# Kernel tuning notes

Hardware: AMD Instinct MI355X
Metric: run time of the kernel (lower is better)

Reference implementation:

```python
"""Hybrid chunk-causal streaming encoder block.

Inputs:  x (BATCH, SEQ, D_MODEL) float32; positions (BATCH, SEQ) int32 absolute stream frame indices.
Per layer l:
  h   = RMSNorm(x)
  cols = h @ W_in   (one combined input projection, columns partitioned among MLA, GLA and branch gates)
  y_A = multi-head latent attention (low-rank q / kv latents, decoupled rotary key), block-causal over CHUNK-frame chunks
  y_B = gated linear attention (low-rank data-dependent decay), chunk-level forward recurrence
  x   = x + W_out( sigmoid(c_A) * (y_A W_A) + sigmoid(c_B) * (y_B W_B) )
  x   = x + PEER(RMSNorm(x))   product-key retrieval over PEER_NKEYS**2 single-neuron experts
Output: RMSNorm_final(x), shape (BATCH, SEQ, D_MODEL).
"""
import jax
import jax.numpy as jnp
from jax import lax
import numpy as np

D_MODEL = 1024
BATCH = 2
SEQ = 8192
DEPTH = 1

CHUNK = 64
Q_BLOCK = 128
EPS = 1e-6
ROPE_THETA = 10000.0

MLA_HEADS = 8
MLA_Q_RANK = 384
MLA_KV_RANK = 256
MLA_NOPE = 64
MLA_ROPE = 32
MLA_V = 64

GLA_HEADS = 4
GLA_DK = 64
GLA_DV = 128
GLA_GATE_RANK = 16
GLA_TAU = 16.0

N_BRANCH = 2

PEER_HEADS = 8
PEER_NKEYS = 128
PEER_HALF = 128
PEER_TOPK = 16
PEER_BLOCK = 128
PEER_EXPERTS = PEER_NKEYS * PEER_NKEYS

IN_SIZES = (MLA_Q_RANK, MLA_KV_RANK, MLA_ROPE, GLA_HEADS * GLA_DK, GLA_HEADS * GLA_DK, GLA_HEADS * GLA_DV, GLA_GATE_RANK, GLA_HEADS * GLA_DV, N_BRANCH * D_MODEL)
IN_WIDTH = sum(IN_SIZES)


def _split_points():
    return [int(s) for s in np.cumsum(IN_SIZES)[:-1]]


def rms_norm(x, g):
    xf = x.astype(jnp.float32)
    y = xf * lax.rsqrt(jnp.mean(xf * xf, axis=-1, keepdims=True) + EPS)
    return (y * g.astype(jnp.float32)).astype(x.dtype)


def apply_rope(x, positions):
    half = x.shape[-1] // 2
    inv_freq = ROPE_THETA ** (-jnp.arange(half, dtype=jnp.float32) / half)
    ang = positions.astype(jnp.float32)[:, :, None, None] * inv_freq
    cos, sin = jnp.cos(ang), jnp.sin(ang)
    xf = x.astype(jnp.float32)
    x1, x2 = xf[..., :half], xf[..., half:]
    return jnp.concatenate([x1 * cos - x2 * sin, x2 * cos + x1 * sin], axis=-1).astype(x.dtype)


def mla_attention(q_lat, kv_lat, k_rope, positions, g_q, w_qb, g_kv, w_kvb):
    B, S, _ = q_lat.shape
    H = MLA_HEADS
    dqk = MLA_NOPE + MLA_ROPE
    q = (rms_norm(q_lat, g_q) @ w_qb).reshape(B, S, H, dqk)
    q = jnp.concatenate([q[..., :MLA_NOPE], apply_rope(q[..., MLA_NOPE:], positions)], axis=-1)
    kv = (rms_norm(kv_lat, g_kv) @ w_kvb).reshape(B, S, H, MLA_NOPE + MLA_V)
    k_nope, v = kv[..., :MLA_NOPE], kv[..., MLA_NOPE:]
    k_pe = apply_rope(k_rope[:, :, None, :], positions)
    k = jnp.concatenate([k_nope, jnp.broadcast_to(k_pe, (B, S, H, MLA_ROPE))], axis=-1)
    scale = dqk ** -0.5
    nb = S // Q_BLOCK
    qb = q.reshape(B, nb, Q_BLOCK, H, dqk).transpose(1, 0, 2, 3, 4)
    key_chunk = jnp.arange(S) // CHUNK

    def block(args):
        qi, i = args
        q_chunk = (i * Q_BLOCK + jnp.arange(Q_BLOCK)) // CHUNK
        s = jnp.einsum('bqhd,bkhd->bhqk', qi, k, preferred_element_type=jnp.float32) * scale
        mask = key_chunk[None, :] <= q_chunk[:, None]
        s = jnp.where(mask[None, None], s, -1e30)
        p = jax.nn.softmax(s, axis=-1)
        return jnp.einsum('bhqk,bkhd->bqhd', p.astype(v.dtype), v)

    out = lax.map(block, (qb, jnp.arange(nb)))
    return out.transpose(1, 0, 2, 3, 4).reshape(B, S, H * MLA_V)


def gla_mixer(q, k, v, gate_lr, out_gate, w_a2, b_a2, g_gn):
    B, S, _ = q.shape
    H, dk, dv = GLA_HEADS, GLA_DK, GLA_DV
    nc = S // CHUNK
    f32 = jnp.float32
    qc = q.astype(f32).reshape(B, nc, CHUNK, H, dk) * (dk ** -0.5)
    kc = k.astype(f32).reshape(B, nc, CHUNK, H, dk)
    vc = v.astype(f32).reshape(B, nc, CHUNK, H, dv)
    log_a = jax.nn.log_sigmoid((gate_lr @ w_a2 + b_a2).astype(f32)) / GLA_TAU
    log_a = log_a.reshape(B, nc, CHUNK, H, dk)
    cum = jnp.cumsum(log_a, axis=2)
    cum_last = cum[:, :, -1]
    k_dec = kc * jnp.exp(cum_last[:, :, None] - cum)
    d_state = jnp.einsum('bclhk,bclhv->bchkv', k_dec, vc)
    chunk_decay = jnp.exp(cum_last)

    def step(state, inp):
        dec, ds = inp
        new = dec[..., None] * state + ds
        return new, new

    s0 = jnp.zeros((B, H, dk, dv), f32)
    _, states = lax.scan(step, s0, (chunk_decay.transpose(1, 0, 2, 3), d_state.transpose(1, 0, 2, 3, 4)))
    o = jnp.einsum('bclhk,cbhkv->bclhv', qc, states)
    o = o * lax.rsqrt(jnp.mean(o * o, axis=-1, keepdims=True) + EPS) * g_gn.astype(f32)
    o = o.reshape(B, S, H * dv) * jax.nn.silu(out_gate.astype(f32))
    return o.astype(q.dtype)


def peer_ffn(h, w_q, sub_keys, u_tab, v_tab):
    B, S, D = h.shape
    T = B * S
    PH, K = PEER_HEADS, PEER_TOPK
    hf = h.reshape(T, D)
    q = (hf @ w_q).reshape(T, PH, 2, PEER_HALF)
    scores = jnp.einsum('thpd,hpnd->thpn', q, sub_keys, preferred_element_type=jnp.float32)
    s, idx = lax.top_k(scores, K)
    cand = (s[:, :, 0, :, None] + s[:, :, 1, None, :]).reshape(T, PH, K * K)
    cand_idx = (idx[:, :, 0, :, None] * PEER_NKEYS + idx[:, :, 1, None, :]).reshape(T, PH, K * K)
    best, pos = lax.top_k(cand, K)
    expert = jnp.take_along_axis(cand_idx, pos, axis=-1)
    gate = jax.nn.softmax(best, axis=-1)
    nb = T // PEER_BLOCK

    def block(args):
        xb, eb, gb = args
        u = jnp.take(u_tab, eb, axis=0)
        a = jax.nn.gelu(jnp.einsum('td,thkd->thk', xb, u, preferred_element_type=jnp.float32), approximate=False)
        c = (a * gb).astype(h.dtype)
        return jnp.einsum('thk,thkd->td', c, jnp.take(v_tab, eb, axis=0))

    y = lax.map(block, (hf.reshape(nb, PEER_BLOCK, D), expert.reshape(nb, PEER_BLOCK, PH, K), gate.reshape(nb, PEER_BLOCK, PH, K)))
    return y.reshape(B, S, D)


def setup_inputs(seed: int = 0) -> dict:
    key = jax.random.key(seed)
    ks = jax.random.split(key, 24)
    L, D = DEPTH, D_MODEL
    f32 = jnp.float32

    def nrm(k, shape, fan_in):
        return jax.random.normal(k, shape, f32) * (fan_in ** -0.5)

    def gain(k, shape):
        return 1.0 + 0.01 * jax.random.normal(k, shape, f32)

    x = jax.random.normal(ks[0], (BATCH, SEQ, D), f32)
    offset = jax.random.randint(ks[1], (BATCH, 1), 0, 4096, dtype=jnp.int32)
    positions = offset + jnp.arange(SEQ, dtype=jnp.int32)[None, :]
    return {
        'x': x,
        'positions': positions,
        'g_mix': gain(ks[2], (L, D)),
        'w_in': nrm(ks[3], (L, D, IN_WIDTH), D),
        'g_q_lat': gain(ks[4], (L, MLA_Q_RANK)),
        'w_qb': nrm(ks[5], (L, MLA_Q_RANK, MLA_HEADS * (MLA_NOPE + MLA_ROPE)), MLA_Q_RANK),
        'g_kv_lat': gain(ks[6], (L, MLA_KV_RANK)),
        'w_kvb': nrm(ks[7], (L, MLA_KV_RANK, MLA_HEADS * (MLA_NOPE + MLA_V)), MLA_KV_RANK),
        'w_a2': nrm(ks[8], (L, GLA_GATE_RANK, GLA_HEADS * GLA_DK), GLA_GATE_RANK),
        'b_a2': 0.1 * jax.random.normal(ks[9], (L, GLA_HEADS * GLA_DK), f32),
        'g_gla': gain(ks[10], (L, GLA_HEADS, GLA_DV)),
        'w_branch_a': nrm(ks[11], (L, MLA_HEADS * MLA_V, D), MLA_HEADS * MLA_V),
        'w_branch_b': nrm(ks[12], (L, GLA_HEADS * GLA_DV, D), GLA_HEADS * GLA_DV),
        'w_out': nrm(ks[13], (L, D, D), D),
        'g_ffn': gain(ks[14], (L, D)),
        'w_peer_q': nrm(ks[15], (L, D, PEER_HEADS * 2 * PEER_HALF), D),
        'peer_sub_keys': nrm(ks[16], (L, PEER_HEADS, 2, PEER_NKEYS, PEER_HALF), PEER_HALF),
        'peer_u': nrm(ks[17], (L, PEER_EXPERTS, D), D),
        'peer_v': nrm(ks[18], (L, PEER_EXPERTS, D), PEER_HEADS * PEER_TOPK),
        'g_final': gain(ks[19], (D,)),
    }


def reference(x, positions, g_mix, w_in, g_q_lat, w_qb, g_kv_lat, w_kvb, w_a2, b_a2, g_gla, w_branch_a, w_branch_b, w_out, g_ffn, w_peer_q, peer_sub_keys, peer_u, peer_v, g_final):
    B, S, D = x.shape
    pts = _split_points()
    for l in range(DEPTH):
        h = rms_norm(x, g_mix[l])
        proj = h @ w_in[l]
        q_lat, kv_lat, k_rope, gq, gk, gv, g_lr, g_out, br = jnp.split(proj, pts, axis=-1)
        y_a = mla_attention(q_lat, kv_lat, k_rope, positions, g_q_lat[l], w_qb[l], g_kv_lat[l], w_kvb[l])
        y_b = gla_mixer(gq, gk, gv, g_lr, g_out, w_a2[l], b_a2[l], g_gla[l])
        gates = jax.nn.sigmoid(br.astype(jnp.float32)).reshape(B, S, N_BRANCH, D)
        merged = gates[:, :, 0] * (y_a @ w_branch_a[l]) + gates[:, :, 1] * (y_b @ w_branch_b[l])
        x = x + merged.astype(x.dtype) @ w_out[l]
        x = x + peer_ffn(rms_norm(x, g_ffn[l]), w_peer_q[l], peer_sub_keys[l], peer_u[l], peer_v[l])
    return rms_norm(x, g_final)
```

## Files before the change

kernel.hip:

```cpp
#include <hip/hip_runtime.h>
#include <cstdio>
#include <cstdint>
#include <cstring>
#include <math.h>

#ifndef MK_N_LAUNCHES
#define MK_N_LAUNCHES 1
#endif
constexpr int N_PHASES = 13;

typedef unsigned short bf16_t;
constexpr int SEQ = 8192, DM = 1024, M_ = 16384, NCH = 128;
constexpr float EPS = 1e-6f;
constexpr int PB_LD = 2816, PA_LD = 1536;
constexpr int PB_BR = 0, PB_GOUT = 2048, PB_GQ = 2560;
constexpr int PA_GV = 0, PA_GK = 512, PA_QLAT = 768, PA_KVLAT = 1152, PA_KROPE = 1408, PA_GLR = 1440;
constexpr int NPROJ = 4352;
constexpr float CQ = 0.10206207261596577f * 1.4426950408889634f;

constexpr size_t MiB = 1u << 20;
constexpr size_t WS_CTL = 0, CTL_ZERO_BYTES = 256 * 1024;
constexpr size_t WS_SSQ = 1 * MiB, WS_SSKV = WS_SSQ + 65536, WS_SSX1 = WS_SSKV + 65536, WS_SS2 = WS_SSX1 + 65536, WS_C128 = WS_SS2 + 65536  , WS_CB = 136 * MiB  , WS_ZP = 56 * MiB  , WS_COS = 2 * MiB, WS_SIN = 3 * MiB;
constexpr size_t WS_DECAY = 1 * MiB + 512 * 1024;
constexpr size_t WS_WIN = 4 * MiB, WS_WQB = 13 * MiB, WS_WKVB = 14 * MiB, WS_WA = 15 * MiB, WS_WB = 16 * MiB, WS_WOUT = 17 * MiB, WS_WPQ = 19 * MiB, WS_KEYS = 23 * MiB;
constexpr size_t WS_PROJB = 24 * MiB, WS_PROJA = 112 * MiB, WS_XN = 160 * MiB, WS_Q = 160 * MiB, WS_K = 184 * MiB, WS_V = 208 * MiB, WS_DST = 224 * MiB;
constexpr size_t WS_YA = 112 * MiB, WS_YB = 128 * MiB, WS_MERGED = 160 * MiB, WS_X1B = 24 * MiB, WS_QP = 56 * MiB, WS_EIDX = 120 * MiB, WS_EGATE = 128 * MiB;
constexpr size_t WS_KPE = 208 * MiB  , WS_UT = 224 * MiB, WS_VT = 240 * MiB, WS_SU = 1 * MiB + 768 * 1024, WS_SV = WS_SU + 65536;
constexpr size_t WS_END = 256 * MiB;

#define GAS __attribute__((address_space(1)))
#define LAS __attribute__((address_space(3)))
typedef float f32x4 __attribute__((ext_vector_type(4)));
typedef unsigned u32x4 __attribute__((ext_vector_type(4)));
typedef unsigned u32x2 __attribute__((ext_vector_type(2)));

__device__ __forceinline__ float bf2f(bf16_t h) { return __uint_as_float(((unsigned)h) << 16); }
__device__ __forceinline__ unsigned f2bf_u(float f) { unsigned u = __float_as_uint(f); return (u + 0x7fffu + ((u >> 16) & 1u)) >> 16; }
__device__ __forceinline__ bf16_t f2bf(float f) { return (bf16_t)f2bf_u(f); }
__device__ __forceinline__ unsigned pk2(float lo, float hi) { return f2bf_u(lo) | (f2bf_u(hi) << 16); }
__device__ __forceinline__ float wave_sum(float v) {
#pragma unroll
    for (int o = 1; o < 64; o <<= 1) v += __shfl_xor(v, o);
    return v;
}
__device__ __forceinline__ float sigmoidf_(float x) { return 1.f / (1.f + __expf(-x)); }

namespace pg8 {
#define PG8_LAS __attribute__((address_space(3)))
typedef short bf16x8 __attribute__((ext_vector_type(8)));
constexpr int BM = 256, BK = 64, HALF = 128, HTB = HALF * BK * 2, STAGE_BYTES = 8 * HTB, NXCD = 8, WGM = 8;
__host__ __device__ __forceinline__ int lds_byte(int r, int c) { const int st = (r >> 4) * 2 + (c >> 5), rr = r & 15, cc = c & 31, ob = rr * 64 + cc * 2; return st * 1024 + (ob ^ (((ob >> 9) & 1) << 5)); }
__host__ __device__ __forceinline__ void stage_rc(int b, int& R, int& C) { const int st = b / 1024, sb = b % 1024, swz = sb ^ (((sb >> 9) & 1) << 5); R = (st >> 1) * 16 + swz / 64; C = (st & 1) * 32 + (swz % 64) / 2; }
__host__ __device__ __forceinline__ int perm32(int rho) { const int n = rho >> 4, i = rho & 15; return 8 * (i >> 2) + 4 * n + (i & 3); }

struct Unit { int pm, pn, sub; const char* A; const char* B; };
struct Gemm { const bf16_t* A; const bf16_t* Bt; const bf16_t* A2; const bf16_t* Bt2; int lda, ldb, M, N, K, chain; };
struct StaticOrder {
    int nM, nN, nwg, G, c, chain; const char *A, *B, *A2, *B2; size_t tsA, tsB;
    __device__ __forceinline__ void init(const Gemm& g, int G_, int c_) { nM = g.M / BM; nN = g.N / BM; nwg = nM * nN; G = G_; c = c_; chain = g.chain; A = (const char*)g.A; B = (const char*)g.Bt; A2 = (const char*)g.A2; B2 = (const char*)g.Bt2;
        tsA = (size_t)BM * g.lda * 2; tsB = (size_t)BM * g.ldb * 2; }
    int pair_mode = 0;
    __device__ __forceinline__ bool next(int i, Unit& u) const {
        if (pair_mode) { const int item = c + (i >> 1) * G; if (item >= nwg / 2) return false; u.pm = 2 * (item >> 3) + (i & 1); u.pn = item & 7; u.sub = 0; u.A = A + (size_t)u.pm * tsA; u.B = B + (size_t)u.pn * tsB; return true; }
        const int r = (chain == 2) ? (i >> 1) : i, sub = (chain == 2) ? (i & 1) : 0;
        const long L = (long)r * G + c; if (L >= nwg) return false;
        int wgid = (int)L; { const int q = nwg / NXCD, rr = nwg % NXCD, xcd = wgid % NXCD, off = wgid / NXCD; wgid = (xcd < rr ? xcd * (q + 1) : rr * (q + 1) + (xcd - rr) * q) + off; }
        const int nig = WGM * nN, gid = wgid / nig, fm = gid * WGM, gsz = (nM - fm) < WGM ? (nM - fm) : WGM;
        u.pm = fm + ((wgid % nig) % gsz); u.pn = (wgid % nig) / gsz; u.sub = sub;
        u.A = (sub ? A2 : A) + (size_t)u.pm * tsA; u.B = (sub ? B2 : B) + (size_t)u.pn * tsB; return true;
    }
};
__device__ __forceinline__ unsigned cvt_pk_bf16(float lo, float hi) { unsigned r; asm volatile("v_cvt_pk_bf16_f32 %0, %1, %2" : "=v"(r) : "v"(lo), "v"(hi)); return r; }

typedef f32x4 AccT[2][2][4][2];
template <class Epi, class Sched, bool ALIGN_EPI>
__device__ __forceinline__ void gemm_phase(PG8_LAS unsigned char* lds, const Gemm g, const Sched& S, const Epi& E) {
    const int tid = threadIdx.x, wid = __builtin_amdgcn_readfirstlane(tid >> 6), lane = tid & 63, wr = wid >> 2, wc = wid & 3, fr = lane & 15, fq = lane >> 4;
    const int K = g.K, nt = K / BK;
    unsigned voffA[2], voffB[2];
#pragma unroll
    for (int i = 0; i < 2; ++i) { int R, C; stage_rc(tid * 16 + i * 8192, R, C); const int Rb = Epi::PERM ? ((R & ~31) + perm32(R & 31)) : R;
        voffA[i] = (unsigned)(R * g.lda + C) * 2u; voffB[i] = (unsigned)(Rb * g.ldb + C) * 2u; }
    const size_t kstep = (size_t)(BK * 2);
    const size_t hsA = (size_t)HALF * g.lda * 2, hsB = (size_t)HALF * g.ldb * 2;
    const unsigned ldsw = (unsigned)wid * 1024u;
    const int aoff = lds_byte(wr * 64 + fr, fq * 8), boff = lds_byte(wc * 32 + fr, fq * 8);
#define PG8_SA(b, h) (((b) * 2 + (h)) * HTB)
#define PG8_SB(b, h) ((4 + (b) * 2 + (h)) * HTB)
#define PG8_STAGE(bufoff, gbase, voff) do { _Pragma("unroll") for (int _i = 0; _i < 2; ++_i) \
        __builtin_amdgcn_global_load_lds((const unsigned*)((const char*)(gbase) + (voff)[_i]), (PG8_LAS unsigned*)(lds + (bufoff) + ldsw + _i * 8192), 16, 0, 0); } while (0)
#define PG8_LDA(dst, b, h) do { _Pragma("unroll") for (int m = 0; m < 4; ++m) _Pragma("unroll") for (int k = 0; k < 2; ++k) dst[m][k] = *(const PG8_LAS bf16x8*)(lds + PG8_SA(b, h) + aoff + m * 2048 + k * 1024); } while (0)
#define PG8_LDB(dst, b, h) do { _Pragma("unroll") for (int n = 0; n < 2; ++n) _Pragma("unroll") for (int k = 0; k < 2; ++k) dst[n][k] = *(const PG8_LAS bf16x8*)(lds + PG8_SB(b, h) + boff + n * 2048 + k * 1024); } while (0)
#define PG8_MMA(ai, bj, At, Bt) do { __builtin_amdgcn_s_setprio(1); _Pragma("unroll") for (int m = 0; m < 4; ++m) _Pragma("unroll") for (int n = 0; n < 2; ++n) _Pragma("unroll") for (int k = 0; k < 2; ++k) \
        acc[ai][bj][m][n] = __builtin_amdgcn_mfma_f32_16x16x32_bf16(Bt[n][k], At[m][k], acc[ai][bj][m][n], 0, 0, 0); __builtin_amdgcn_s_setprio(0); } while (0)
#define PG8_WAIT_V(n) asm volatile("s_waitcnt vmcnt(" #n ")" ::: "memory")
#define PG8_WAIT_L(n) asm volatile("s_waitcnt lgkmcnt(" #n ")" ::: "memory")
#define PG8_BAR __builtin_amdgcn_s_barrier()
#define PG8_SCHED __builtin_amdgcn_sched_barrier(0)
    Unit cur, nxt; int ui = 0;
    if (!S.next(0, cur)) return;
    f32x4 acc[2][2][4][2];
#pragma unroll
    for (int a = 0; a < 2; ++a)
#pragma unroll
        for (int b = 0; b < 2; ++b)
#pragma unroll
            for (int m = 0; m < 4; ++m)
#pragma unroll
                for (int n = 0; n < 2; ++n) acc[a][b][m][n] = (f32x4){0.f, 0.f, 0.f, 0.f};
    bf16x8 At[4][2], B0[2][2], B1[2][2];
    const char* cA = cur.A; const char* cB = cur.B;
    PG8_STAGE(PG8_SB(0, 0), cB, voffB); PG8_STAGE(PG8_SB(0, 1), cB + hsB, voffB); PG8_STAGE(PG8_SA(0, 0), cA, voffA); PG8_STAGE(PG8_SA(0, 1), cA + hsA, voffA);
    if (wr == 1) PG8_BAR;
    PG8_WAIT_V(2); PG8_BAR;
    PG8_STAGE(PG8_SB(1, 0), cB + kstep, voffB); PG8_STAGE(PG8_SA(1, 0), cA + kstep, voffA); PG8_STAGE(PG8_SB(1, 1), cB + hsB + kstep, voffB);
    PG8_WAIT_V(6); PG8_BAR;
    for (;;) {
        const bool has_next = S.next(ui + 1, nxt);
        const char* nA = has_next ? nxt.A : cA; const char* nB = has_next ? nxt.B : cB;
        for (int t = 0; t < nt; t += 2) {
            const bool last = (t == nt - 2);
            const char* a1 = cA + (size_t)(t + 1) * kstep;
            const char* a2 = last ? nA : cA + (size_t)(t + 2) * kstep; const char* b2 = last ? nB : cB + (size_t)(t + 2) * kstep;
            const char* a3 = a2 + kstep; const char* b3 = b2 + kstep;
            PG8_LDB(B0, 0, 0); PG8_LDB(B1, 0, 1); PG8_SCHED; PG8_LDA(At, 0, 0); PG8_STAGE(PG8_SA(1, 1), a1 + hsA, voffA);
            PG8_WAIT_V(8); PG8_WAIT_L(0); PG8_BAR; PG8_MMA(0, 0, At, B0); PG8_MMA(0, 1, At, B1); PG8_BAR; PG8_SCHED;
            PG8_LDA(At, 0, 1); PG8_STAGE(PG8_SB(0, 0), b2, voffB); PG8_STAGE(PG8_SB(0, 1), b2 + hsB, voffB); PG8_STAGE(PG8_SA(0, 0), a2, voffA);
            PG8_WAIT_V(8); PG8_WAIT_L(0); PG8_BAR; PG8_MMA(1, 0, At, B0); PG8_MMA(1, 1, At, B1); PG8_BAR; PG8_SCHED;
            PG8_LDB(B0, 1, 0); PG8_LDB(B1, 1, 1); PG8_SCHED; PG8_LDA(At, 1, 0); PG8_STAGE(PG8_SA(0, 1), a2 + hsA, voffA);
            PG8_WAIT_V(8); PG8_WAIT_L(0); PG8_BAR; PG8_MMA(0, 0, At, B0); PG8_MMA(0, 1, At, B1); PG8_BAR; PG8_SCHED;
            PG8_LDA(At, 1, 1); PG8_STAGE(PG8_SB(1, 0), b3, voffB); PG8_STAGE(PG8_SB(1, 1), b3 + hsB, voffB); PG8_STAGE(PG8_SA(1, 0), a3, voffA);
            PG8_WAIT_V(8); PG8_WAIT_L(0); PG8_BAR; PG8_MMA(1, 0, At, B0); PG8_MMA(1, 1, At, B1); PG8_BAR; PG8_SCHED;
        }
        if constexpr (ALIGN_EPI) { if (wr == 0) PG8_BAR; }
        E(acc, cur, wr, wc, fr, fq);
        if (!has_next) break;
        if (!(Epi::CHAIN && nxt.sub != 0)) {
#pragma unroll
            for (int a = 0; a < 2; ++a)
#pragma unroll
                for (int b = 0; b < 2; ++b)
#pragma unroll
                    for (int m = 0; m < 4; ++m)
#pragma unroll
                        for (int n = 0; n < 2; ++n) acc[a][b][m][n] = (f32x4){0.f, 0.f, 0.f, 0.f};
        }
        cur = nxt; cA = nA; cB = nB; ++ui;
        if constexpr (ALIGN_EPI) { if (wr == 1) PG8_BAR; }
    }
    PG8_WAIT_V(0);
    if constexpr (!ALIGN_EPI) { if (wr == 0) PG8_BAR; }
    PG8_BAR;
#undef PG8_SA
#undef PG8_SB
#undef PG8_STAGE
#undef PG8_LDA
#undef PG8_LDB
#undef PG8_MMA
#undef PG8_WAIT_V
#undef PG8_WAIT_L
#undef PG8_BAR
#undef PG8_SCHED
}

struct EpiProj {
    static constexpr bool PERM = true, CHAIN = false;
    bf16_t* pb; bf16_t* pa; float* ssq; float* sskv;
    __device__ __forceinline__ void operator()(AccT& acc, const Unit& u, int wr, int wc, int fr, int fq) const {
        const int row0 = u.pm * BM + wr * 64 + fr;
#pragma unroll
        for (int bj = 0; bj < 2; ++bj) {
            const int hk = u.pn * 2 + bj;
            bf16_t* base; int ld; float* ss = nullptr;
            if (hk < 22) { base = pb + hk * 128; ld = PB_LD; } else { const int ha = hk - 22; base = pa + ha * 128; ld = PA_LD; if (ha >= 6 && ha <= 8) ss = ssq; else if (ha == 9 || ha == 10) ss = sskv; }
            base += wc * 32 + 8 * fq;
#pragma unroll
            for (int ai = 0; ai < 2; ++ai)
#pragma unroll
                for (int m = 0; m < 4; ++m) { const int row = row0 + ai * HALF + m * 16; const f32x4 v0 = acc[ai][bj][m][0], v1 = acc[ai][bj][m][1];
                    u32x4 w; w.x = cvt_pk_bf16(v0[0], v0[1]); w.y = cvt_pk_bf16(v0[2], v0[3]); w.z = cvt_pk_bf16(v1[0], v1[1]); w.w = cvt_pk_bf16(v1[2], v1[3]);
                    *(u32x4*)(base + (size_t)row * ld) = w;
                    if (ss) { float s = (v0[0] * v0[0] + v0[1] * v0[1]) + (v0[2] * v0[2] + v0[3] * v0[3]) + (v1[0] * v1[0] + v1[1] * v1[1]) + (v1[2] * v1[2] + v1[3] * v1[3]);
                        s += __shfl_xor(s, 16); s += __shfl_xor(s, 32); if (fq == 0) atomicAdd(ss + row, s); } }
        }
    }
};
struct EpiQ {
    static constexpr bool PERM = false, CHAIN = false;
    bf16_t* Q; const float* ssq; const float* cs; const float* sn;
    __device__ __forceinline__ void operator()(AccT& acc, const Unit& u, int wr, int wc, int fr, int fq) const {
        const int row0 = u.pm * BM + wr * 64 + fr;
#pragma unroll
        for (int ai = 0; ai < 2; ++ai)
#pragma unroll
            for (int m = 0; m < 4; ++m) { const int row = row0 + ai * HALF + m * 16; const float rr = rsqrtf(ssq[row] * (1.f / 384.f) + EPS) * CQ;
#pragma unroll
                for (int bj = 0; bj < 2; ++bj) { const int G = u.pn * 8 + bj * 4 + wc;
                    f32x4 x0 = acc[ai][bj][m][0], x1 = acc[ai][bj][m][1];
                    if (G % 3 == 2) { const f32x4 c = *(const f32x4*)(cs + (size_t)row * 16 + 4 * fq), s = *(const f32x4*)(sn + (size_t)row * 16 + 4 * fq);
                        const f32x4 o0 = x0 * c - x1 * s, o1 = x1 * c + x0 * s; x0 = o0; x1 = o1; }
                    x0 = x0 * rr; x1 = x1 * rr;
                    bf16_t* p = Q + (size_t)row * 768 + G * 32 + 4 * fq;
                    u32x2 w0, w1; w0.x = cvt_pk_bf16(x0[0], x0[1]); w0.y = cvt_pk_bf16(x0[2], x0[3]); w1.x = cvt_pk_bf16(x1[0], x1[1]); w1.y = cvt_pk_bf16(x1[2], x1[3]);
                    *(u32x2*)p = w0; *(u32x2*)(p + 16) = w1; } }
    }
};
struct EpiKV {
    static constexpr bool PERM = true, CHAIN = false;
    bf16_t* Kb; bf16_t* Vb; const float* sskv;
    __device__ __forceinline__ void operator()(AccT& acc, const Unit& u, int wr, int wc, int fr, int fq) const {
        const int row0 = u.pm * BM + wr * 64 + fr;
#pragma unroll
        for (int ai = 0; ai < 2; ++ai)
#pragma unroll
            for (int m = 0; m < 4; ++m) { const int row = row0 + ai * HALF + m * 16; const float rr = rsqrtf(sskv[row] * (1.f / 256.f) + EPS);
#pragma unroll
                for (int bj = 0; bj < 2; ++bj) { const int head = u.pn * 2 + bj; const f32x4 v0 = acc[ai][bj][m][0] * rr, v1 = acc[ai][bj][m][1] * rr;
                    u32x4 w; w.x = cvt_pk_bf16(v0[0], v0[1]); w.y = cvt_pk_bf16(v0[2], v0[3]); w.z = cvt_pk_bf16(v1[0], v1[1]); w.w = cvt_pk_bf16(v1[2], v1[3]);
                    bf16_t* p = (wc < 2) ? Kb + (size_t)row * 768 + head * 96 + wc * 32 + 8 * fq : Vb + (size_t)row * 512 + head * 64 + (wc - 2) * 32 + 8 * fq;
                    *(u32x4*)p = w; } }
    }
};
struct EpiMerge {
    static constexpr bool PERM = true, CHAIN = true;
    const bf16_t* pb; bf16_t* merged;
    __device__ __forceinline__ void operator()(AccT& acc, const Unit& u, int wr, int wc, int fr, int fq) const {
        const int row0 = u.pm * BM + wr * 64 + fr, col0 = u.pn * BM + wc * 32 + 8 * fq;
#pragma unroll
        for (int ai = 0; ai < 2; ++ai)
#pragma unroll
            for (int m = 0; m < 4; ++m) { const int row = row0 + ai * HALF + m * 16;
#pragma unroll
                for (int bj = 0; bj < 2; ++bj) { const int col = col0 + bj * HALF;
                    const u32x4 gb = *(const u32x4*)(pb + (size_t)row * PB_LD + PB_BR + 1024 + col);
                    float eb[8];
#pragma unroll
                    for (int e = 0; e < 4; ++e) { eb[2 * e] = 1.f + __builtin_amdgcn_exp2f(__uint_as_float(gb[e] << 16) * -1.4426950408889634f); eb[2 * e + 1] = 1.f + __builtin_amdgcn_exp2f(__uint_as_float(gb[e] & 0xffff0000u) * -1.4426950408889634f); }
                    if (u.sub == 0) {
                        const u32x4 ga = *(const u32x4*)(pb + (size_t)row * PB_LD + PB_BR + col);
#pragma unroll
                        for (int e = 0; e < 4; ++e) { const float ea0 = 1.f + __builtin_amdgcn_exp2f(__uint_as_float(ga[e] << 16) * -1.4426950408889634f), ea1 = 1.f + __builtin_amdgcn_exp2f(__uint_as_float(ga[e] & 0xffff0000u) * -1.4426950408889634f);
                            const int i0 = 2 * e, i1 = 2 * e + 1;
                            acc[ai][bj][m][i0 >> 2][i0 & 3] *= eb[i0] * __builtin_amdgcn_rcpf(ea0); acc[ai][bj][m][i1 >> 2][i1 & 3] *= eb[i1] * __builtin_amdgcn_rcpf(ea1); }
                    } else {
                        const f32x4 v0 = acc[ai][bj][m][0], v1 = acc[ai][bj][m][1];
                        float sb[8];
#pragma unroll
                        for (int e = 0; e < 8; ++e) sb[e] = __builtin_amdgcn_rcpf(eb[e]);
                        u32x4 w; w.x = cvt_pk_bf16(v0[0] * sb[0], v0[1] * sb[1]); w.y = cvt_pk_bf16(v0[2] * sb[2], v0[3] * sb[3]); w.z = cvt_pk_bf16(v1[0] * sb[4], v1[1] * sb[5]); w.w = cvt_pk_bf16(v1[2] * sb[6], v1[3] * sb[7]);
                        *(u32x4*)(merged + (size_t)row * DM + col) = w; } } }
    }
};
struct EpiX1 {
    static constexpr bool PERM = false, CHAIN = false;
    const float* x; float* x1; bf16_t* x1b; float* ssx1;
    __device__ __forceinline__ void operator()(AccT& acc, const Unit& u, int wr, int wc, int fr, int fq) const {
        const int row0 = u.pm * BM + wr * 64 + fr, col0 = u.pn * BM + wc * 32 + 4 * fq;
#pragma unroll
        for (int ai = 0; ai < 2; ++ai)
#pragma unroll
            for (int m = 0; m < 4; ++m) { const int row = row0 + ai * HALF + m * 16; const size_t off = (size_t)row * DM + col0; float s = 0.f;
#pragma unroll
                for (int bj = 0; bj < 2; ++bj)
#pragma unroll
                    for (int n = 0; n < 2; ++n) { const size_t o = off + bj * HALF + n * 16; const f32x4 v = *(const f32x4*)(x + o) + acc[ai][bj][m][n];
                        *(f32x4*)(x1 + o) = v; u32x2 w; w.x = cvt_pk_bf16(v[0], v[1]); w.y = cvt_pk_bf16(v[2], v[3]); *(u32x2*)(x1b + o) = w;
                        s += (v[0] * v[0] + v[1] * v[1]) + (v[2] * v[2] + v[3] * v[3]); }
                s += __shfl_xor(s, 16); s += __shfl_xor(s, 32); if (fq == 0) atomicAdd(ssx1 + row, s); }
    }
};
struct EpiQP {
    static constexpr bool PERM = true, CHAIN = false;
    bf16_t* qp; const float* ssx1;
    __device__ __forceinline__ void operator()(AccT& acc, const Unit& u, int wr, int wc, int fr, int fq) const {
        const int row0 = u.pm * BM + wr * 64 + fr, col0 = u.pn * BM + wc * 32 + 8 * fq;
#pragma unroll
        for (int ai = 0; ai < 2; ++ai)
#pragma unroll
            for (int m = 0; m < 4; ++m) { const int row = row0 + ai * HALF + m * 16; const float rr = rsqrtf(ssx1[row] * (1.f / 1024.f) + EPS);
#pragma unroll
                for (int bj = 0; bj < 2; ++bj) { const f32x4 v0 = acc[ai][bj][m][0] * rr, v1 = acc[ai][bj][m][1] * rr;
                    u32x4 w; w.x = cvt_pk_bf16(v0[0], v0[1]); w.y = cvt_pk_bf16(v0[2], v0[3]); w.z = cvt_pk_bf16(v1[0], v1[1]); w.w = cvt_pk_bf16(v1[2], v1[3]);
                    *(u32x4*)(qp + (size_t)row * 2048 + col0 + bj * HALF) = w; } }
    }
};
}


namespace att {
typedef short bf16x8 __attribute__((ext_vector_type(8)));
typedef short s16x4 __attribute__((ext_vector_type(4)));
typedef float f32x16 __attribute__((ext_vector_type(16)));
constexpr int NW = 8, QBLK = 32, KVBLK = 64, QB = NW * QBLK;
constexpr int QS = 768, KS = 768, VS = 512, OS = 512;
constexpr int SHM_V = KVBLK * 64 * 2, SHM_K = KVBLK * 256;
constexpr int LDS_BYTES = 2 * SHM_V + 2 * SHM_K + NW * 64 * 4;
constexpr float THR = 8.f;
#define KSWZ(row, colB) ((row) * 256 + ((colB) ^ (((row) & 15) << 4)))
#define SBAR() __builtin_amdgcn_sched_barrier(0)
__device__ __forceinline__ int v_st(int k, int c) { const int kk = (k & ~0xC) | ((k & 4) << 1) | ((k & 8) >> 1); return ((kk >> 3) * 2 + (c >> 5)) * 512 + ((kk & 7) * 32 + (c & 31)) * 2; }
__device__ __forceinline__ int v_rd_base(int lane) { return ((lane & 3) << 3) | (((lane >> 2) & 3) << 6) | (((lane >> 4) & 1) << 5) | (((lane >> 5) & 1) << 8); }
constexpr int v_rd_off(int d0, int ks, int half) { return d0 * 512 + ks * 2048 + half * 1024; }
__device__ __forceinline__ int crow(int r, int hi) { return (r & 3) + 8 * (r >> 2) + 4 * hi; }
__device__ __forceinline__ unsigned cvtpk(float lo, float hi) { unsigned r; asm volatile("v_cvt_pk_bf16_f32 %0, %1, %2" : "=v"(r) : "v"(lo), "v"(hi)); return r; }
__device__ __forceinline__ bf16x8 load8(const bf16_t* p) { return *reinterpret_cast<const bf16x8*>(p); }
__device__ __forceinline__ void partialSM(f32x16& p0, f32x16& p1, float& m_reg, float& mn, float& alpha) {
    float pmax = p0[0]; for (int r = 1; r < 16; ++r) pmax = fmaxf(pmax, p0[r]); for (int r = 0; r < 16; ++r) pmax = fmaxf(pmax, p1[r]);
    { auto rr = __builtin_amdgcn_permlane32_swap(__float_as_uint(pmax), __float_as_uint(pmax), false, false);
      pmax = fmaxf(__uint_as_float(rr[0]), __uint_as_float(rr[1])); }
    if (__builtin_expect(__all((pmax - m_reg) <= THR), 1)) { mn = m_reg; alpha = 1.f; }
    else { mn = fmaxf(m_reg, pmax); alpha = __builtin_amdgcn_exp2f(m_reg - mn); m_reg = mn; }
    for (int r = 0; r < 16; ++r) p0[r] = p0[r] - mn; for (int r = 0; r < 16; ++r) p1[r] = p1[r] - mn;
    for (int r = 0; r < 16; ++r) p0[r] = __builtin_amdgcn_exp2f(p0[r]);
}
__device__ __forceinline__ void finishSM(f32x16& p0, f32x16& p1, float alpha, float& l_reg, bf16x8& pa0, bf16x8& pa1, bf16x8& pa2, bf16x8& pa3) {
    for (int r = 0; r < 16; ++r) p1[r] = __builtin_amdgcn_exp2f(p1[r]);
    float ps = 0; for (int r = 0; r < 16; ++r) ps += p0[r]; for (int r = 0; r < 16; ++r) ps += p1[r];
    { auto rr = __builtin_amdgcn_permlane32_swap(__float_as_uint(ps), __float_as_uint(ps), false, false);
      ps = __uint_as_float(rr[0]) + __uint_as_float(rr[1]); }
    l_reg = l_reg * alpha + ps;
#define PK4(P, B_, OUT) do { unsigned a0 = cvtpk(P[B_+0], P[B_+1]), a1 = cvtpk(P[B_+2], P[B_+3]);                          \
        unsigned b0 = cvtpk(P[B_+4], P[B_+5]), b1 = cvtpk(P[B_+6], P[B_+7]);                                             \
        auto r0 = __builtin_amdgcn_permlane32_swap(a0, b0, false, false); auto r1 = __builtin_amdgcn_permlane32_swap(a1, b1, false, false); \
        u32x4 w = {r0[0], r1[0], r0[1], r1[1]}; OUT = *reinterpret_cast<bf16x8*>(&w); } while (0)
    PK4(p0, 0, pa0); PK4(p0, 8, pa1); PK4(p1, 0, pa2); PK4(p1, 8, pa3);
#undef PK4
}
template <int KB>
__device__ __forceinline__ void qkt(f32x16& p0, f32x16& p1, const char* K_lds, int r32, int hi, const bf16x8* qr) {
    p0 = f32x16{}; p1 = f32x16{};
#pragma unroll
    for (int d0 = 0; d0 < 6; ++d0) { const char* a = K_lds + KB * SHM_K + KSWZ(r32, (d0 * 16 + hi * 8) * 2);
        bf16x8 b0 = *reinterpret_cast<const bf16x8*>(a);
        bf16x8 b1 = *reinterpret_cast<const bf16x8*>(a + 32 * 256);
        p0 = __builtin_amdgcn_mfma_f32_32x32x16_bf16(b0, qr[d0], p0, 0, 0, 0);
        p1 = __builtin_amdgcn_mfma_f32_32x32x16_bf16(b1, qr[d0], p1, 0, 0, 0); }
}
template <int VB>
__device__ __forceinline__ void pv_tile(f32x16* o, int vb0, bf16x8 pa0, bf16x8 pa1, bf16x8 pa2, bf16x8 pa3) {
#define TRRD(dst, off) asm volatile("ds_read_b64_tr_b16 %0, %1 offset:%2" : "=&v"(dst) : "v"(vb0), "i"(off) : "memory")
#define PV_D0(d0) do { s16x4 l0, l1, l2, l3, h0, h1, h2, h3; constexpr int b_ = VB * SHM_V + v_rd_off(d0, 0, 0);   \
        TRRD(l0, b_); TRRD(h0, b_ + 1024); TRRD(l1, b_ + 2048); TRRD(h1, b_ + 3072); TRRD(l2, b_ + 4096); TRRD(h2, b_ + 5120); TRRD(l3, b_ + 6144); TRRD(h3, b_ + 7168); \
        asm volatile("s_waitcnt lgkmcnt(0)" ::: "memory"); SBAR();   \
        o[d0] = __builtin_amdgcn_mfma_f32_32x32x16_bf16(pa0, (bf16x8){l0[0], l0[1], l0[2], l0[3], h0[0], h0[1], h0[2], h0[3]}, o[d0], 0, 0, 0);   \
        o[d0] = __builtin_amdgcn_mfma_f32_32x32x16_bf16(pa1, (bf16x8){l1[0], l1[1], l1[2], l1[3], h1[0], h1[1], h1[2], h1[3]}, o[d0], 0, 0, 0);   \
        o[d0] = __builtin_amdgcn_mfma_f32_32x32x16_bf16(pa2, (bf16x8){l2[0], l2[1], l2[2], l2[3], h2[0], h2[1], h2[2], h2[3]}, o[d0], 0, 0, 0);   \
        o[d0] = __builtin_amdgcn_mfma_f32_32x32x16_bf16(pa3, (bf16x8){l3[0], l3[1], l3[2], l3[3], h3[0], h3[1], h3[2], h3[3]}, o[d0], 0, 0, 0); } while (0)
    PV_D0(0); PV_D0(1);
#undef PV_D0
#undef TRRD
}
struct BlockRef { const bf16_t* Q; const bf16_t* K; const bf16_t* KPE; const bf16_t* V; bf16_t* O; int P0; };
struct Seam { bf16x8 qr[6]; bf16x8 st_v0, st_v1, st_k0, st_k1; };
#define ROWK(p, k0, rr) ((p) + (size_t)((k0) + (rr)) * kstr)
#define ROWV(p, k0, rr) ((p) + (size_t)((k0) + (rr)) * VS + sc)
#define VMW() asm volatile("s_waitcnt vmcnt(0)" ::: "memory")
#define VMWN(n) asm volatile("s_waitcnt vmcnt(%0)" :: "i"(n) : "memory")
#define SLOAD_H(Kp, Vp, k0) do { if (vact) { S.st_v0 = load8(ROWV(Vp, k0, sr)); S.st_v1 = load8(ROWV(Vp, k0, 32 + sr)); }              \
                                 if (kact) { S.st_k0 = load8(ROWK(Kp, k0, sr)); S.st_k1 = load8(ROWK(Kp, k0, 32 + sr)); } } while (0)
#define SWRITE_HK(bf) do { if (kact) { *(bf16x8*)(K_lds + (bf) * SHM_K + kws) = S.st_k0; *(bf16x8*)(K_lds + (bf) * SHM_K + kws + 32 * 256) = S.st_k1; } } while (0)
#define SWRITE_HV(bf) do { if (vact) { *(bf16x8*)(V_lds + (bf) * SHM_V + vst0) = S.st_v0; *(bf16x8*)(V_lds + (bf) * SHM_V + vst1) = S.st_v1; } } while (0)
#define SWRITE_H(bf) do { SWRITE_HV(bf); SWRITE_HK(bf); } while (0)
__device__ __forceinline__ void attn_prime(const BlockRef& cur, char* lds, Seam& S) {
    const int tid = threadIdx.x, wid = __builtin_amdgcn_readfirstlane(tid >> 6), lane = tid & 63, r32 = lane & 31, hi = lane >> 5;
    const int sr = tid >> 4, sc = (tid & 15) * 8, kws = KSWZ(sr, sc * 2); char* K_lds = lds + 2 * SHM_V;
    const bool kact = (tid & 15) < 12, vact = (tid & 15) < 8;
#pragma unroll
    for (int d0 = 0; d0 < 6; ++d0) S.qr[d0] = load8(cur.Q + (size_t)(wid * QBLK + r32) * QS + d0 * 16 + hi * 8);
    const bf16_t* kp0 = (tid & 15) < 8 ? cur.K + sc : cur.KPE + (sc - 64); const int kstr = (tid & 15) < 8 ? KS : 32;
    SLOAD_H(kp0, cur.V, 0); VMW(); SWRITE_HK(0);
    __syncthreads();
}
__device__ __forceinline__ void attn_block(const BlockRef& cur, const BlockRef& nxt, char* lds, Seam& S) {
    const int tid = threadIdx.x, wid = __builtin_amdgcn_readfirstlane(tid >> 6), lane = tid & 63, r32 = lane & 31, hi = lane >> 5;
    const int NT = (cur.P0 + QB - 1) / KVBLK + 1;
    const int qlo = cur.P0 + wid * QBLK;
    const int qvis = qlo | 63;
    char* V_lds = lds; char* K_lds = lds + 2 * SHM_V;
    float* ws = (float*)(lds + 2 * SHM_V + 2 * SHM_K) + wid * 64; float* li_l = ws, * al_l = ws + 32;
    float m_reg = -1e30f, l_reg = 0; f32x16 o[2] = {};
    const int sr = tid >> 4, sc = (tid & 15) * 8, vst0 = v_st(sr, sc & 63), vst1 = v_st(32 + sr, sc & 63), kws = KSWZ(sr, sc * 2);
    const bool kact = (tid & 15) < 12, vact = (tid & 15) < 8;
    const int vb0 = (int)(uintptr_t)V_lds + v_rd_base(lane);
    const int kstr = (tid & 15) < 8 ? KS : 32;
    const bf16_t* Kh = (tid & 15) < 8 ? cur.K + sc : cur.KPE + (sc - 64); const bf16_t* Vh = cur.V;
    const bf16_t* Knx = (tid & 15) < 8 ? nxt.K + sc : nxt.KPE + (sc - 64);
#define RESC(a) do { if (__any((a) < 1.f)) { if (hi == 0) al_l[r32] = (a); asm volatile("s_waitcnt lgkmcnt(0)" ::: "memory");              \
                     for (int d_ = 0; d_ < 2; ++d_) for (int r = 0; r < 16; ++r) o[d_][r] *= al_l[crow(r, hi)]; } } while (0)
#define KBASE(t) ((t) * KVBLK)
#define MASKT(P0_, P1_, t) do { if (__builtin_amdgcn_readfirstlane((int)(KBASE(t) > qvis))) { const float NEG_ = -__builtin_inff(); _Pragma("unroll") for (int r = 0; r < 16; ++r) { P0_[r] = NEG_; P1_[r] = NEG_; } asm volatile("" : "+v"(P0_), "+v"(P1_)); } } while (0)
    constexpr int NQL = 6;
#define SEAM_K0() do { VMWN(NQL); SWRITE_HK(0); SBAR(); } while (0)
    f32x16 pA0, pA1, pB0, pB1; float mnA, mnB, alA, alB; bf16x8 pa0, pa1, pa2, pa3;
    SWRITE_HV(0); SBAR();
    if (NT > 1) { SLOAD_H(Kh, Vh, KBASE(1)); }
    SBAR(); qkt<0>(pA0, pA1, K_lds, r32, hi, S.qr);
    MASKT(pA0, pA1, 0); partialSM(pA0, pA1, m_reg, mnA, alA);
    if (NT > 1) { VMW(); SWRITE_H(1); }
    __syncthreads();
#define HALF_STEP(PX0, PX1, mnX, alX, PY0, PY1, alY, t, KB, VB, SB) do {                                                      \
        SBAR(); qkt<KB>(PX0, PX1, K_lds, r32, hi, S.qr);                                             \
        finishSM(PY0, PY1, alY, l_reg, pa0, pa1, pa2, pa3); SBAR();                                                           \
        if ((t) + 1 < NT) { SLOAD_H(Kh, Vh, KBASE((t) + 1)); SBAR(); }                                               \
        pv_tile<VB>(o, vb0, pa0, pa1, pa2, pa3); MASKT(PX0, PX1, (t)); partialSM(PX0, PX1, m_reg, mnX, alX);                                        \
        __syncthreads();                                                                                                      \
        if ((t) + 1 < NT) { VMW(); SWRITE_H(SB); }                                                                          \
        RESC(alX); __syncthreads(); } while (0)
    for (int t = 1; t + 1 < NT; t += 2) {
        HALF_STEP(pB0, pB1, mnB, alB, pA0, pA1, alA, t, 1, 0, 0);
        HALF_STEP(pA0, pA1, mnA, alA, pB0, pB1, alB, t + 1, 0, 1, 1);
    }
    const bool even = (NT & 1) == 0;
    if (even) { SBAR(); qkt<1>(pB0, pB1, K_lds, r32, hi, S.qr); SBAR(); }
    SLOAD_H(Knx, nxt.V, 0); SBAR();
#pragma unroll
    for (int d0 = 0; d0 < 6; ++d0) S.qr[d0] = load8(nxt.Q + (size_t)(wid * QBLK + r32) * QS + d0 * 16 + hi * 8);
    SBAR();
    finishSM(pA0, pA1, alA, l_reg, pa0, pa1, pa2, pa3); SBAR();
    pv_tile<0>(o, vb0, pa0, pa1, pa2, pa3);
    if (even) { MASKT(pB0, pB1, NT - 1); partialSM(pB0, pB1, m_reg, mnB, alB); __syncthreads(); RESC(alB);
        finishSM(pB0, pB1, alB, l_reg, pa0, pa1, pa2, pa3); SBAR(); pv_tile<1>(o, vb0, pa0, pa1, pa2, pa3); }
    SBAR(); SEAM_K0();
    if (hi == 0) li_l[r32] = l_reg; asm volatile("s_waitcnt lgkmcnt(0)" ::: "memory");
    float rli[16];
#pragma unroll
    for (int r = 0; r < 16; ++r) rli[r] = __builtin_amdgcn_rcpf(li_l[crow(r, hi)]);
    bf16_t* Ow = cur.O + (size_t)(wid * QBLK) * OS;
#pragma unroll
    for (int r = 0; r < 16; ++r) { const int orow = crow(r, hi);
#pragma unroll
        for (int d0 = 0; d0 < 2; ++d0) { const float v = o[d0][r] * rli[r];
            const float vn = __shfl_xor(v, 1);
            if ((r32 & 1) == 0) *(unsigned*)(Ow + (size_t)orow * OS + d0 * 32 + r32) = cvtpk(v, vn); } }
    __syncthreads();
#undef RESC
#undef KBASE
#undef MASKT
#undef SEAM_K0
#undef HALF_STEP
}


__device__ __forceinline__ void partialSM_rel(f32x16& p0, f32x16& p1, float& m_ref, f32x16& negm, float& alpha) {
    float pmax = p0[0]; for (int r = 1; r < 16; ++r) pmax = fmaxf(pmax, p0[r]); for (int r = 0; r < 16; ++r) pmax = fmaxf(pmax, p1[r]);
    { auto rr = __builtin_amdgcn_permlane32_swap(__float_as_uint(pmax), __float_as_uint(pmax), false, false);
      pmax = fmaxf(__uint_as_float(rr[0]), __uint_as_float(rr[1])); }
    if (__builtin_expect(__all(pmax <= THR), 1)) { alpha = 1.f; }
    else { const float d = fmaxf(pmax, 0.f); alpha = __builtin_amdgcn_exp2f(-d); m_ref += d;
        for (int r = 0; r < 16; ++r) { p0[r] -= d; p1[r] -= d; }
        for (int r = 0; r < 16; ++r) negm[r] = -m_ref; asm volatile("" : "+v"(negm)); }
    for (int r = 0; r < 16; ++r) p0[r] = __builtin_amdgcn_exp2f(p0[r]);
}

__device__ __forceinline__ void finishSM_direct(f32x16& p0, f32x16& p1, float alpha, float& l_reg, bf16x8& pa0, bf16x8& pa1, bf16x8& pa2, bf16x8& pa3) {
    for (int r = 0; r < 16; ++r) p1[r] = __builtin_amdgcn_exp2f(p1[r]);
    float ps = 0; for (int r = 0; r < 16; ++r) ps += p0[r]; for (int r = 0; r < 16; ++r) ps += p1[r];
    { auto rr = __builtin_amdgcn_permlane32_swap(__float_as_uint(ps), __float_as_uint(ps), false, false);
      ps = __uint_as_float(rr[0]) + __uint_as_float(rr[1]); }
    l_reg = l_reg * alpha + ps;
#define PK8(P, B_, OUT) do { u32x4 w = {cvtpk(P[B_+0], P[B_+1]), cvtpk(P[B_+2], P[B_+3]), cvtpk(P[B_+4], P[B_+5]), cvtpk(P[B_+6], P[B_+7])}; OUT = *reinterpret_cast<bf16x8*>(&w); } while (0)
    PK8(p0, 0, pa0); PK8(p0, 8, pa1); PK8(p1, 0, pa2); PK8(p1, 8, pa3);
#undef PK8
}

#define TRRD2(dst, vb, off) asm volatile("ds_read_b64_tr_b16 %0, %1 offset:%2" : "=&v"(dst) : "v"(vb), "i"(off) : "memory")
struct VFrag { s16x4 l0, l1, l2, l3, h0, h1, h2, h3; };
__device__ __forceinline__ void pv_issue(VFrag& f, int vb, int d0off) {
    if (d0off == 0) { TRRD2(f.l0, vb, 0); TRRD2(f.h0, vb, 1024); TRRD2(f.l1, vb, 2048); TRRD2(f.h1, vb, 3072); TRRD2(f.l2, vb, 4096); TRRD2(f.h2, vb, 5120); TRRD2(f.l3, vb, 6144); TRRD2(f.h3, vb, 7168); }
    else { TRRD2(f.l0, vb, 512); TRRD2(f.h0, vb, 1536); TRRD2(f.l1, vb, 2560); TRRD2(f.h1, vb, 3584); TRRD2(f.l2, vb, 4608); TRRD2(f.h2, vb, 5632); TRRD2(f.l3, vb, 6656); TRRD2(f.h3, vb, 7680); }
}
#define VF8(f, k) (bf16x8){f.l##k[0], f.l##k[1], f.l##k[2], f.l##k[3], f.h##k[0], f.h##k[1], f.h##k[2], f.h##k[3]}
__device__ __forceinline__ void pv_mma(f32x16& o, const VFrag& f, bf16x8 pa0, bf16x8 pa1, bf16x8 pa2, bf16x8 pa3) {
    o = __builtin_amdgcn_mfma_f32_32x32x16_bf16(pa0, VF8(f, 0), o, 0, 0, 0); o = __builtin_amdgcn_mfma_f32_32x32x16_bf16(pa1, VF8(f, 1), o, 0, 0, 0);
    o = __builtin_amdgcn_mfma_f32_32x32x16_bf16(pa2, VF8(f, 2), o, 0, 0, 0); o = __builtin_amdgcn_mfma_f32_32x32x16_bf16(pa3, VF8(f, 3), o, 0, 0, 0);
}
constexpr int D_V = 0, D_K = 4 * SHM_V, D_WS = D_K + 3 * SHM_K, D_Q = D_WS + NW * 64 * 4, D_BYTES = D_Q + NW * 6144;
__device__ __forceinline__ void qkt_rt(f32x16& p0, f32x16& p1, const char* Kslot, int r32, int hi, const char* qfr  , const f32x16& negm) {
    p0 = negm; p1 = negm;
#pragma unroll
    for (int d0 = 0; d0 < 6; ++d0) { const char* a = Kslot + KSWZ(r32, (d0 * 16 + hi * 8) * 2);
        bf16x8 b0 = *reinterpret_cast<const bf16x8*>(a);
        bf16x8 b1 = *reinterpret_cast<const bf16x8*>(a + 32 * 256);
        const bf16x8 q = *reinterpret_cast<const bf16x8*>(qfr + d0 * 1024);
        p0 = __builtin_amdgcn_mfma_f32_32x32x16_bf16(b0, q, p0, 0, 0, 0);
        p1 = __builtin_amdgcn_mfma_f32_32x32x16_bf16(b1, q, p1, 0, 0, 0); }
}

__device__ __forceinline__ void qkt_pipe(f32x16& p0, f32x16& p1, int kbase  , const int (&koff)[6], int qaddr, const f32x16& negm) {
    p0 = negm; p1 = negm;
    bf16x8 ka[3], kb[3], qq[3];
#define QK_LD(set, d0) asm volatile("ds_read_b128 %0, %3\n\tds_read_b128 %1, %3 offset:8192\n\tds_read_b128 %2, %4 offset:%5" : "=&v"(ka[set]), "=&v"(kb[set]), "=&v"(qq[set]) : "v"(kbase + koff[d0]), "v"(qaddr), "i"((d0) * 1024) : "memory")
#define QK_MM(set) do { p0 = __builtin_amdgcn_mfma_f32_32x32x16_bf16(ka[set], qq[set], p0, 0, 0, 0); p1 = __builtin_amdgcn_mfma_f32_32x32x16_bf16(kb[set], qq[set], p1, 0, 0, 0); } while (0)
    QK_LD(0, 0); QK_LD(1, 1); QK_LD(2, 2);
    asm volatile("s_waitcnt lgkmcnt(6)" ::: "memory"); SBAR(); QK_MM(0); SBAR(); QK_LD(0, 3);
    asm volatile("s_waitcnt lgkmcnt(6)" ::: "memory"); SBAR(); QK_MM(1); SBAR(); QK_LD(1, 4);
    asm volatile("s_waitcnt lgkmcnt(6)" ::: "memory"); SBAR(); QK_MM(2); SBAR(); QK_LD(2, 5);
    asm volatile("s_waitcnt lgkmcnt(6)" ::: "memory"); SBAR(); QK_MM(0); SBAR();
    asm volatile("s_waitcnt lgkmcnt(3)" ::: "memory"); SBAR(); QK_MM(1); SBAR();
    asm volatile("s_waitcnt lgkmcnt(0)" ::: "memory"); SBAR(); QK_MM(2); SBAR();
#undef QK_LD
#undef QK_MM
}
__device__ __forceinline__ void attn_block_dma(const BlockRef& cur, char* lds) {
    typedef __attribute__((address_space(3))) unsigned lds_u32;
    const int tid = threadIdx.x, wid = __builtin_amdgcn_readfirstlane(tid >> 6), lane = tid & 63, r32 = lane & 31, hi = lane >> 5;
    const int NT = (cur.P0 + QB - 1) / KVBLK + 1;
    const int qlo = cur.P0 + wid * QBLK, qvis = qlo | 63;
    float* ws = (float*)(lds + D_WS) + wid * 64; float* li_l = ws, * al_l = ws + 32;
    float m_reg = 0.f, l_reg = 0; f32x16 o[2] = {}; f32x16 negm = {}; asm volatile("" : "+v"(negm));
    const int vb0 = (int)(uintptr_t)(lds + D_V) + v_rd_base(lane);
    const bf16_t* ksrc[2]; int kstep[2];
#pragma unroll
    for (int j = 0; j < 2; ++j) { const int row = 4 * (2 * wid + j) + (lane >> 4), chunk = (lane & 15) ^ (row & 15);
        if (chunk >= 8 && chunk < 12) { ksrc[j] = cur.KPE + (size_t)row * 32 + (chunk - 8) * 8; kstep[j] = KVBLK * 32; }
        else { ksrc[j] = cur.K + (size_t)row * KS + (chunk < 8 ? chunk * 8 : 0); kstep[j] = KVBLK * KS; } }
    const bf16_t* vsrc; { const int k = wid * 8 + ((lane & 31) >> 2); vsrc = cur.V + (size_t)k * VS + (lane >> 5) * 32 + (lane & 3) * 8; }
#define DMA_TILE(t) do { const int ks_ = (t) % 3, vs_ = (t) & 3; \
        __builtin_amdgcn_global_load_lds((const unsigned*)(ksrc[0] + (size_t)(t) * kstep[0]), (lds_u32*)(lds + D_K + ks_ * SHM_K + (2 * wid) * 1024), 16, 0, 0); \
        __builtin_amdgcn_global_load_lds((const unsigned*)(ksrc[1] + (size_t)(t) * kstep[1]), (lds_u32*)(lds + D_K + ks_ * SHM_K + (2 * wid + 1) * 1024), 16, 0, 0); \
        __builtin_amdgcn_global_load_lds((const unsigned*)(vsrc + (size_t)(t) * KVBLK * VS), (lds_u32*)(lds + D_V + vs_ * SHM_V + wid * 1024), 16, 0, 0); } while (0)
#define WAITV(n) asm volatile("s_waitcnt vmcnt(" #n ")" ::: "memory")
#define BAR() do { asm volatile("s_waitcnt lgkmcnt(0)" ::: "memory"); __builtin_amdgcn_s_barrier(); asm volatile("" ::: "memory"); SBAR(); } while (0)
#define RESC(a) do { if (__any((a) < 1.f)) { if (hi == 0) al_l[r32] = (a); asm volatile("s_waitcnt lgkmcnt(0)" ::: "memory");              \
                     for (int d_ = 0; d_ < 2; ++d_) for (int r = 0; r < 16; ++r) o[d_][r] *= al_l[crow(r, hi)]; } } while (0)
#define MASKT(P0_, P1_, t) do { if (__builtin_amdgcn_readfirstlane((int)((t) * KVBLK > qvis))) { const float NEG_ = -__builtin_inff(); _Pragma("unroll") for (int r = 0; r < 16; ++r) { P0_[r] = NEG_; P1_[r] = NEG_; } asm volatile("" : "+v"(P0_), "+v"(P1_)); } } while (0)
    char* qfr = lds + D_Q + wid * 6144 + lane * 16; const int qaddr = (int)(uintptr_t)qfr; const int kbase0 = (int)(uintptr_t)(lds + D_K);
    int koff[6];
#pragma unroll
    for (int d0 = 0; d0 < 6; ++d0) koff[d0] = KSWZ(r32, (d0 * 16 + hi * 8) * 2);
    { bf16x8 qr[6];
#pragma unroll
      for (int d0 = 0; d0 < 6; ++d0) qr[d0] = load8(cur.Q + (size_t)(wid * QBLK + r32) * QS + d0 * 16 + hi * 8);
#pragma unroll
      for (int d0 = 0; d0 < 6; ++d0) *reinterpret_cast<bf16x8*>(qfr + d0 * 1024) = qr[d0]; }
    asm volatile("s_waitcnt vmcnt(0) lgkmcnt(0)" ::: "memory");
    DMA_TILE(0); DMA_TILE(1);
    WAITV(3); BAR();
    f32x16 pA0, pA1, pB0, pB1; float mnA, mnB, alA, alB; bf16x8 pa0, pa1, pa2, pa3;
    DMA_TILE(2);
    qkt_pipe(pA0, pA1, kbase0, koff, qaddr, negm);
    MASKT(pA0, pA1, 0); partialSM_rel(pA0, pA1, m_reg, negm, alA);
    WAITV(3); BAR();
#define STEP(PX0, PX1, mnX, alX, PY0, PY1, alY, t) do { \
        if ((t) + 2 < NT) DMA_TILE((t) + 2); \
        SBAR(); { VFrag f0_, f1_; const int vb_ = vb0 + (((t) - 1) & 3) * SHM_V; \
        qkt_pipe(PX0, PX1, kbase0 + ((t) % 3) * SHM_K, koff, qaddr, negm); SBAR(); pv_issue(f0_, vb_, 0); pv_issue(f1_, vb_, 512);     \
        finishSM_direct(PY0, PY1, alY, l_reg, pa0, pa1, pa2, pa3); SBAR(); \
        asm volatile("s_waitcnt lgkmcnt(0)" ::: "memory"); SBAR(); pv_mma(o[0], f0_, pa0, pa1, pa2, pa3); pv_mma(o[1], f1_, pa0, pa1, pa2, pa3); } \
        MASKT(PX0, PX1, (t)); partialSM_rel(PX0, PX1, m_reg, negm, alX); \
        if ((t) + 2 < NT) { WAITV(3); } else { WAITV(0); } BAR(); \
        RESC(alX); } while (0)
    for (int t = 1; t + 1 < NT; t += 2) {
        STEP(pB0, pB1, mnB, alB, pA0, pA1, alA, t);
        STEP(pA0, pA1, mnA, alA, pB0, pB1, alB, t + 1);
    }
    SBAR(); qkt_pipe(pB0, pB1, kbase0 + ((NT - 1) % 3) * SHM_K, koff, qaddr, negm);
    finishSM_direct(pA0, pA1, alA, l_reg, pa0, pa1, pa2, pa3); SBAR();
    pv_tile<0>(o, vb0 + ((NT - 2) & 3) * SHM_V, pa0, pa1, pa2, pa3);
    MASKT(pB0, pB1, NT - 1); partialSM_rel(pB0, pB1, m_reg, negm, alB); RESC(alB);
    finishSM_direct(pB0, pB1, alB, l_reg, pa0, pa1, pa2, pa3); SBAR(); pv_tile<0>(o, vb0 + ((NT - 1) & 3) * SHM_V, pa0, pa1, pa2, pa3);
    if (hi == 0) li_l[r32] = l_reg; asm volatile("s_waitcnt lgkmcnt(0)" ::: "memory");
    float rli[16];
#pragma unroll
    for (int r = 0; r < 16; ++r) rli[r] = __builtin_amdgcn_rcpf(li_l[crow(r, hi)]);
    bf16_t* Ow = cur.O + (size_t)(wid * QBLK) * OS;
#pragma unroll
    for (int r = 0; r < 16; ++r) { const int orow = crow(r, hi);
#pragma unroll
        for (int d0 = 0; d0 < 2; ++d0) { const float v = o[d0][r] * rli[r];
            const float vn = __shfl_xor(v, 1);
            if ((r32 & 1) == 0) *(unsigned*)(Ow + (size_t)orow * OS + d0 * 32 + r32) = cvtpk(v, vn); } }
    asm volatile("s_waitcnt vmcnt(0)" ::: "memory");
    __syncthreads();
#undef DMA_TILE
#undef WAITV
#undef BAR
#undef RESC
#undef MASKT
#undef STEP
}
#undef ROWK
#undef ROWV
#undef VMW
#undef VMWN
#undef SLOAD_H
#undef SWRITE_HK
#undef SWRITE_HV
#undef SWRITE_H
#undef KSWZ
#undef SBAR
}

namespace gla {
typedef short bf16x8 __attribute__((ext_vector_type(8)));
typedef short s16x4 __attribute__((ext_vector_type(4)));
typedef float f32x16 __attribute__((ext_vector_type(16)));
template <int NCB> __device__ __forceinline__ int t_st(int k, int c) { const int kk = (k & ~0xC) | ((k & 4) << 1) | ((k & 8) >> 1); return ((kk >> 3) * NCB + (c >> 5)) * 512 + ((kk & 7) * 32 + (c & 31)) * 2; }
__device__ __forceinline__ int t_rd_base(int lane) { return ((lane & 3) << 3) | (((lane >> 2) & 3) << 6) | (((lane >> 4) & 1) << 5) | (((lane >> 5) & 1) << 8); }
template <int NCB> constexpr int t_rd_off(int d0, int ks, int half) { return d0 * 512 + ks * (NCB * 1024) + half * (NCB * 512); }
#define GLA_TRRD(dst, addr, off) asm volatile("ds_read_b64_tr_b16 %0, %1 offset:%2" : "=&v"(dst) : "v"(addr), "i"(off) : "memory")
__device__ __forceinline__ int crow(int r, int hi) { return (r & 3) + 8 * (r >> 2) + 4 * hi; }
}

#define XB_TMO      128
#define XB_XCNT(j)  (256  + 64 * (j))
#define XB_XSUB(j)  (1280 + 64 * (j))
#define XB_XGEN(j)  (2304 + 64 * (j))
#define XB_TOP      3328
#define XB_TOPGEN   3392
#define XCD_BAR_WORDS 3456
#define XB_SPIN_CAP (1u << 18)
__device__ __forceinline__ unsigned xb_ld(unsigned* p)              { return __hip_atomic_load(p, __ATOMIC_RELAXED, __HIP_MEMORY_SCOPE_AGENT); }
__device__ __forceinline__ unsigned xb_add(unsigned* p, unsigned v) { return __hip_atomic_fetch_add(p, v, __ATOMIC_RELAXED, __HIP_MEMORY_SCOPE_AGENT); }
__device__ __forceinline__ unsigned xb_xcc_id() { return (unsigned)__builtin_amdgcn_s_getreg((3 << 11) | 20) & 0xFu; }
#define XB_SPIN(cond, bar) do { unsigned _sp = 0; while (cond) { __builtin_amdgcn_s_sleep(1); \
    if ((++_sp & 255u) == 0u) { if (xb_ld(&(bar)[XB_TMO])) break; if (_sp > XB_SPIN_CAP) { atomicAdd(&(bar)[XB_TMO], 1u); break; } } } } while (0)
struct XcdBarrier { unsigned* bar; unsigned x; volatile LAS unsigned* st; };
__device__ __forceinline__ XcdBarrier xcd_barrier_post(unsigned* bar, volatile LAS unsigned* st) {
    XcdBarrier b; b.bar = bar; b.x = xb_xcc_id(); b.st = st;
    if (threadIdx.x == 0) st[2] = xb_add(&bar[XB_XCNT(b.x)], 1u);
    return b;
}
__device__ __forceinline__ void xcd_barrier_complete(unsigned* bar, unsigned x, unsigned& nloc, unsigned& nx) {
    const unsigned G = gridDim.x * gridDim.y * gridDim.z;
    unsigned sum, cnt, mine, sp = 0u;
    for (;;) {
        sum = 0u; cnt = 0u; mine = 0u;
#pragma unroll
        for (unsigned j = 0; j < 16; ++j) { const unsigned c = xb_ld(&bar[XB_XCNT(j)]); sum += c; cnt += (c > 0u) ? 1u : 0u; mine = (j == x) ? c : mine; }
        if (sum == G) break;
        __builtin_amdgcn_s_sleep(1);
        if ((++sp & 255u) == 0u) { if (xb_ld(&bar[XB_TMO])) break; if (sp > XB_SPIN_CAP) { atomicAdd(&bar[XB_TMO], 1u); break; } }
    }
    nloc = mine > 0u ? mine : 1u; nx = cnt > 0u ? cnt : 1u;
}
__device__ __forceinline__ void xcd_barrier(const XcdBarrier& b) {
    asm volatile("s_waitcnt vmcnt(0)" ::: "memory");
    __syncthreads();
    if (threadIdx.x == 0) {
        unsigned* bar = b.bar;
        __builtin_amdgcn_s_waitcnt(0);
        unsigned nloc = b.st[0], nx = b.st[1];
        if (nloc == 0u) { xcd_barrier_complete(bar, b.x, nloc, nx); b.st[0] = nloc; b.st[1] = nx; }
        const unsigned old = xb_add(&bar[XB_XSUB(b.x)], 1u);
        const unsigned gen = old / nloc;
        if (old + 1u == (gen + 1u) * nloc) {
            __builtin_amdgcn_fence(__ATOMIC_RELEASE, "agent");
            asm volatile("s_waitcnt vmcnt(0)" ::: "memory");
            const unsigned og = xb_add(&bar[XB_TOP], 1u);
            const unsigned tg = og / nx;
            if (og + 1u == (tg + 1u) * nx) xb_add(&bar[XB_TOPGEN], 1u);
            else XB_SPIN(xb_ld(&bar[XB_TOPGEN]) == tg, bar);
            __builtin_amdgcn_fence(__ATOMIC_ACQUIRE, "agent");
            xb_add(&bar[XB_XGEN(b.x)], 1u);
            asm volatile("s_waitcnt vmcnt(0)" ::: "memory");
        } else {
            XB_SPIN(xb_ld(&bar[XB_XGEN(b.x)]) == gen, bar);
            __builtin_amdgcn_fence(__ATOMIC_ACQUIRE, "agent");
            asm volatile("s_waitcnt vmcnt(0)" ::: "memory");
        }
    }
    __syncthreads();
}

constexpr int NWAVES = 8;
constexpr int RING_BYTES = 131072, LDS_BYTES = 147456, LDSCTL_OFF = LDS_BYTES - 1024, MISC_OFF = LDSCTL_OFF + 320;
constexpr int CW_BAR = 4096;
constexpr int CW_QCTR = 16384;

struct Args { const void* in[20]; float* out; unsigned char* ws; int ph_lo, ph_hi; };

__device__ __forceinline__ int win_srccol(int n) {
    if (n < 2048) return 2224 + n;
    if (n < 2560) return 1712 + (n - 2048);
    if (n < 2816) return 672 + (n - 2560);
    if (n < 3328) return 1184 + (n - 2816);
    if (n < 3584) return 928 + (n - 3328);
    if (n < 3968) return 0 + (n - 3584);
    if (n < 4224) return 384 + (n - 3968);
    if (n < 4256) return 640 + (n - 4224);
    if (n < 4272) return 1696 + (n - 4256);
    return -1;
}
__device__ __forceinline__ void transpose_item(const float* __restrict__ W, int K, int Nsrc, bf16_t* __restrict__ WT, int Nout, const float* __restrict__ kscale, bool winperm, float* scr, int item, int lane) {
    const int nblk = Nout / 32, kb = item / nblk, nb = item % nblk, k0 = 64 * kb, n0 = 32 * nb;
    const int n = n0 + (lane & 31); const int sc = winperm ? win_srccol(n) : n;
    float tv[32];
#pragma unroll
    for (int i = 0; i < 32; ++i) { const int kk = 2 * i + (lane >> 5); tv[i] = (sc >= 0) ? W[(size_t)(k0 + kk) * Nsrc + sc] : 0.f; }
#pragma unroll
    for (int i = 0; i < 32; ++i) { const int kk = 2 * i + (lane >> 5); float v = tv[i]; if (kscale) v *= kscale[k0 + kk]; scr[kk * 33 + (lane & 31)] = v; }
    asm volatile("s_waitcnt lgkmcnt(0)" ::: "memory");
    const int c = lane & 7;
#pragma unroll
    for (int j = 0; j < 4; ++j) { const int nn = (lane >> 3) + 8 * j; const float* s = scr + (8 * c) * 33 + nn;
        u32x4 o; o.x = pk2(s[0 * 33], s[1 * 33]); o.y = pk2(s[2 * 33], s[3 * 33]); o.z = pk2(s[4 * 33], s[5 * 33]); o.w = pk2(s[6 * 33], s[7 * 33]);
        *(u32x4*)(WT + (size_t)(n0 + nn) * K + k0 + 8 * c) = o; }
    asm volatile("s_waitcnt lgkmcnt(0)" ::: "memory");
}

#define TOPK_INSERT(tv, ti, vv, ii) do { float v_ = (vv); int i_ = (ii); \
    _Pragma("unroll") for (int q_ = 0; q_ < 16; ++q_) { const bool gt_ = (v_ > tv[q_]) || (v_ == tv[q_] && i_ < ti[q_]); const float tv_ = tv[q_]; const int ti_ = ti[q_]; \
        tv[q_] = gt_ ? v_ : tv_; ti[q_] = gt_ ? i_ : ti_; v_ = gt_ ? tv_ : v_; i_ = gt_ ? ti_ : i_; } } while (0)

template <int OFFS> __device__ __forceinline__ void quant_rows2(const float* __restrict__ tab, const float* __restrict__ g, unsigned char* __restrict__ qt, float* __restrict__ sc, int row0, int lane) {
    f32x4 v[2][4];
#pragma unroll
    for (int rr = 0; rr < 2; ++rr)
#pragma unroll
        for (int j = 0; j < 4; ++j) v[rr][j] = *(const f32x4*)(tab + (size_t)(row0 + rr) * 1024 + 16 * lane + 4 * j);
#pragma unroll
    for (int rr = 0; rr < 2; ++rr) {
        float mx = 0.f;
#pragma unroll
        for (int j = 0; j < 4; ++j) { if (g) v[rr][j] = v[rr][j] * *(const f32x4*)(g + 16 * lane + 4 * j);
            mx = fmaxf(mx, fmaxf(fmaxf(fabsf(v[rr][j][0]), fabsf(v[rr][j][1])), fmaxf(fabsf(v[rr][j][2]), fabsf(v[rr][j][3])))); }
#pragma unroll
        for (int o = 1; o < 64; o <<= 1) mx = fmaxf(mx, __shfl_xor(mx, o));
        mx = fmaxf(mx, 1e-30f);
        const float inv = 127.f / mx;
        u32x4 w;
#pragma unroll
        for (int j = 0; j < 4; ++j) { unsigned b = 0;
#pragma unroll
            for (int e = 0; e < 4; ++e) { const int q = (int)rintf(v[rr][j][e] * inv) + OFFS; b |= ((unsigned)q & 0xffu) << (8 * e); }
            w[j] = b; }
        *(u32x4*)(qt + (size_t)(lane >> 3) * (16384 * 128) + (size_t)(row0 + rr) * 128 + 16 * (lane & 7)) = w;
        if (lane == 0) sc[row0 + rr] = mx * (1.f / 127.f);
    }
}
typedef __bf16 bf2_t __attribute__((ext_vector_type(2)));
__device__ __forceinline__ float dot2_bf16(unsigned a, unsigned b, float acc) { return __builtin_amdgcn_fdot2_f32_bf16(__builtin_bit_cast(bf2_t, a), __builtin_bit_cast(bf2_t, b), acc, false); }
__global__ void __launch_bounds__(NWAVES * 64, 2) fwd(Args args) {
    extern __shared__ __attribute__((aligned(16))) unsigned char lds[];
    const int tid = threadIdx.x, lane = tid & 63, wave = __builtin_amdgcn_readfirstlane(tid >> 6);
    const int G = gridDim.x; int vcu; { const int bx = blockIdx.x; vcu = (G % 8 == 0) ? (bx % 8) * (G / 8) + bx / 8 : bx; }
    const int gw = vcu * NWAVES + wave, NGW = G * NWAVES, gtid = vcu * 512 + tid, NT = G * 512;
    unsigned char* ws = args.ws;
    const float* x = (const float*)args.in[0]; const int* positions = (const int*)args.in[1];
    const float* g_mix = (const float*)args.in[2]; const float* w_in = (const float*)args.in[3]; const float* g_q_lat = (const float*)args.in[4]; const float* w_qb = (const float*)args.in[5];
    const float* g_kv_lat = (const float*)args.in[6]; const float* w_kvb = (const float*)args.in[7]; const float* w_a2 = (const float*)args.in[8]; const float* b_a2 = (const float*)args.in[9];
    const float* g_gla = (const float*)args.in[10]; const float* w_branch_a = (const float*)args.in[11]; const float* w_branch_b = (const float*)args.in[12]; const float* w_out = (const float*)args.in[13];
    const float* g_ffn = (const float*)args.in[14]; const float* w_peer_q = (const float*)args.in[15]; const float* sub_keys = (const float*)args.in[16]; const float* peer_u = (const float*)args.in[17];
    const float* peer_v = (const float*)args.in[18]; const float* g_final = (const float*)args.in[19];
    float* out = args.out;
    float* SSQ = (float*)(ws + WS_SSQ); float* SSKV = (float*)(ws + WS_SSKV); float* SSX1 = (float*)(ws + WS_SSX1); float* COS = (float*)(ws + WS_COS); float* SIN = (float*)(ws + WS_SIN);
    float* DECAY = (float*)(ws + WS_DECAY);
    bf16_t* WIN = (bf16_t*)(ws + WS_WIN); bf16_t* WQB = (bf16_t*)(ws + WS_WQB); bf16_t* WKVB = (bf16_t*)(ws + WS_WKVB); bf16_t* WA = (bf16_t*)(ws + WS_WA); bf16_t* WB = (bf16_t*)(ws + WS_WB);
    bf16_t* WOUT = (bf16_t*)(ws + WS_WOUT); bf16_t* WPQ = (bf16_t*)(ws + WS_WPQ); bf16_t* KEYS = (bf16_t*)(ws + WS_KEYS);
    bf16_t* PROJB = (bf16_t*)(ws + WS_PROJB); bf16_t* PROJA = (bf16_t*)(ws + WS_PROJA); bf16_t* XN = (bf16_t*)(ws + WS_XN);
    bf16_t* Q = (bf16_t*)(ws + WS_Q); bf16_t* K = (bf16_t*)(ws + WS_K); bf16_t* KPE = (bf16_t*)(ws + WS_KPE); float* DST = out; bf16_t* V = (bf16_t*)((unsigned char*)out + 32 * MiB); bf16_t* STB = (bf16_t*)((unsigned char*)out + 48 * MiB);
    bf16_t* YA = (bf16_t*)(ws + WS_YA); bf16_t* YB = (bf16_t*)(ws + WS_YB); bf16_t* MERGED = (bf16_t*)(ws + WS_MERGED); bf16_t* X1B = (bf16_t*)(ws + WS_X1B); bf16_t* QP = (bf16_t*)(ws + WS_QP);
    int* EIDX = (int*)(ws + WS_EIDX); float* EGATE = (float*)(ws + WS_EGATE); unsigned char* UT = ws + WS_UT; unsigned char* VT = ws + WS_VT; float* SU = (float*)(ws + WS_SU); float* SV = (float*)(ws + WS_SV); float* SS2 = (float*)(ws + WS_SS2); float* ZP = (float*)(ws + WS_ZP); float* CS = (float*)(ws + WS_C128); signed char* CQ = (signed char*)(ws + WS_CB);

    for (int u = tid; u < (LDS_BYTES - LDSCTL_OFF) / 4; u += NWAVES * 64) ((unsigned*)(lds + LDSCTL_OFF))[u] = 0u;
    __syncthreads();
    XcdBarrier bar; bar.bar = (unsigned*)(ws + WS_CTL) + CW_BAR; bar.x = 0; bar.st = nullptr;
    if (MK_N_LAUNCHES == 1) bar = xcd_barrier_post((unsigned*)(ws + WS_CTL) + CW_BAR, (volatile LAS unsigned*)(lds + MISC_OFF) + 8);
    const int ph_lo_ = args.ph_lo, ph_hi_ = args.ph_hi;
#define IN(k) (ph_lo_ <= (k) && (k) < ph_hi_)
#define SEAM(k) do { if (MK_N_LAUNCHES == 1) { if (IN(k) && IN((k) + 1)) xcd_barrier(bar); } } while (0)
    PG8_LAS unsigned char* ring = (PG8_LAS unsigned char*)lds;

    if (IN(0)) {
        for (int i = gtid; i < 4 * M_; i += NT) SSQ[i] = 0.f;
        float* scr = (float*)(lds + wave * 16384);
        constexpr int I_WIN = 16 * (NPROJ / 32), I_QB = 6 * 24, I_KVB = 4 * 32, I_A = 8 * 32, I_OUT = 16 * 32, I_PQ = 16 * 64;
        constexpr int NITEMS = I_WIN + I_QB + I_KVB + 2 * I_A + I_OUT + I_PQ;
        for (int it = gw; it < NITEMS; it += NGW) {
            int r = it;
            if (r < I_WIN) { transpose_item(w_in, 1024, 4272, WIN, NPROJ, nullptr, true, scr, r, lane); continue; } r -= I_WIN;
            if (r < I_QB) { transpose_item(w_qb, 384, 768, WQB, 768, g_q_lat, false, scr, r, lane); continue; } r -= I_QB;
            if (r < I_KVB) { transpose_item(w_kvb, 256, 1024, WKVB, 1024, g_kv_lat, false, scr, r, lane); continue; } r -= I_KVB;
            if (r < I_A) { transpose_item(w_branch_a, 512, 1024, WA, 1024, nullptr, false, scr, r, lane); continue; } r -= I_A;
            if (r < I_A) { transpose_item(w_branch_b, 512, 1024, WB, 1024, nullptr, false, scr, r, lane); continue; } r -= I_A;
            if (r < I_OUT) { transpose_item(w_out, 1024, 1024, WOUT, 1024, nullptr, false, scr, r, lane); continue; } r -= I_OUT;
            transpose_item(w_peer_q, 1024, 2048, WPQ, 2048, g_ffn, false, scr, r, lane);
        }
        for (int i = gtid; i < 16 * 128 * 128; i += NT) KEYS[i] = f2bf(sub_keys[i]);
        for (int i = gtid; i < M_ * 16; i += NT) { const int m = i >> 4, f = i & 15;
            const double inv = pow(10000.0, -(double)f / 16.0); const double ang = (double)positions[m] * inv;
            COS[i] = (float)cos(ang); SIN[i] = (float)sin(ang); }
        for (int row = gw * 2; row < M_; row += NGW * 2) {
            f32x4 v[2][4];
#pragma unroll
            for (int rr = 0; rr < 2; ++rr)
#pragma unroll
                for (int j = 0; j < 4; ++j) v[rr][j] = ((const f32x4*)(x + (size_t)(row + rr) * DM))[lane + 64 * j];
#pragma unroll
            for (int rr = 0; rr < 2; ++rr) { float ss = 0.f;
#pragma unroll
                for (int j = 0; j < 4; ++j) ss += (v[rr][j][0] * v[rr][j][0] + v[rr][j][1] * v[rr][j][1]) + (v[rr][j][2] * v[rr][j][2] + v[rr][j][3] * v[rr][j][3]);
                ss = wave_sum(ss); const float r = rsqrtf(ss * (1.f / DM) + EPS);
#pragma unroll
                for (int j = 0; j < 4; ++j) { const int c = 4 * (lane + 64 * j); const f32x4 gg = *(const f32x4*)(g_mix + c);
                    u32x2 w; w.x = pk2(v[rr][j][0] * r * gg[0], v[rr][j][1] * r * gg[1]); w.y = pk2(v[rr][j][2] * r * gg[2], v[rr][j][3] * r * gg[3]);
                    *(u32x2*)(XN + (size_t)(row + rr) * DM + c) = w; } }
        }
    }
    SEAM(0);
    if (MK_N_LAUNCHES == 1 && IN(0) && IN(1)) { if (tid == 0) { unsigned ord = 0; for (unsigned j = 0; j < 16; ++j) if (j < bar.x && xb_ld(&bar.bar[XB_XCNT(j)]) > 0u) ++ord; bar.st[3] = ord; } __syncthreads(); }
    if (IN(1)) {
        pg8::Gemm g{XN, WIN, nullptr, nullptr, DM, DM, M_, NPROJ, DM, 1}; pg8::StaticOrder S; S.init(g, G, (int)blockIdx.x);
        pg8::EpiProj E{PROJB, PROJA, SSQ, SSKV};
        pg8::gemm_phase<pg8::EpiProj, pg8::StaticOrder, true>(ring, g, S, E);
        { const int nwg_ = (M_ / 256) * (NPROJ / 256), rem_ = nwg_ % G, c_ = (int)blockIdx.x; const int nq_ = rem_ ? G - rem_ : G, qi_ = rem_ ? c_ - rem_ : c_;
          if (qi_ >= 0) for (int row = 2 * (qi_ * NWAVES + wave); row < 32768; row += 2 * nq_ * NWAVES) {
              if (row < 16384) quant_rows2<0>(peer_u, g_ffn, UT, SU, row, lane); else quant_rows2<0>(peer_v, nullptr, VT, SV, row - 16384, lane); } }
    }
    SEAM(1);
    if (IN(2)) {
        { pg8::Gemm g{PROJA + PA_QLAT, WQB, nullptr, nullptr, PA_LD, 384, M_, 768, 384, 1}; pg8::StaticOrder S; S.init(g, G, (int)blockIdx.x);
          pg8::EpiQ E{Q, SSQ, COS, SIN}; pg8::gemm_phase<pg8::EpiQ, pg8::StaticOrder, true>(ring, g, S, E); }
        { pg8::Gemm g{PROJA + PA_KVLAT, WKVB, nullptr, nullptr, PA_LD, 256, M_, 1024, 256, 1}; pg8::StaticOrder S; S.init(g, G, (int)blockIdx.x);
          pg8::EpiKV E{K, V, SSKV}; pg8::gemm_phase<pg8::EpiKV, pg8::StaticOrder, true>(ring, g, S, E); }
        for (int i = gtid; i < M_ * 32; i += NT) { const int m = i >> 5, j = i & 31; const bf16_t* kr = PROJA + (size_t)m * PA_LD + PA_KROPE; float o;
            if (j < 16) { const float x1 = bf2f(kr[j]), x2 = bf2f(kr[j + 16]); o = x1 * COS[m * 16 + j] - x2 * SIN[m * 16 + j]; }
            else { const int f = j - 16; const float x2 = bf2f(kr[j]), x1 = bf2f(kr[j - 16]); o = x2 * COS[m * 16 + f] + x1 * SIN[m * 16 + f]; }
            KPE[i] = f2bf(o); }
        __syncthreads();
        {
            const int r32 = lane & 31, hi5 = lane >> 5;
            unsigned char* gvt = lds; unsigned char* kdt = lds + 16384;
            const int tbase = (int)(uintptr_t)lds + gla::t_rd_base(lane);
            for (int unit = vcu; unit < 2 * NCH * 4; unit += G) {
                const int h = unit & 3, bc = unit >> 2, t0 = bc * 64;
                {
                    const int sr = tid >> 4, ch = tid & 15;
#pragma unroll
                    for (int rr = 0; rr < 2; ++rr) { const int row = sr + 32 * rr; const u32x4 v = *(const u32x4*)(PROJA + (size_t)(t0 + row) * PA_LD + PA_GV + h * 128 + ch * 8);
                        *(u32x4*)(gvt + gla::t_st<4>(row, ch * 8)) = v; }
                }
                {
                    const int k0 = wave * 8; const bf16_t* prow = PROJA + (size_t)(t0 + lane) * PA_LD;
                    const u32x4 ga = *(const u32x4*)(prow + PA_GLR), gb = *(const u32x4*)(prow + PA_GLR + 8), gkv = *(const u32x4*)(prow + PA_GK + h * 64 + k0);
                    float glr[16];
#pragma unroll
                    for (int q = 0; q < 4; ++q) { glr[2 * q] = __uint_as_float(ga[q] << 16); glr[2 * q + 1] = __uint_as_float(ga[q] & 0xffff0000u); glr[8 + 2 * q] = __uint_as_float(gb[q] << 16); glr[8 + 2 * q + 1] = __uint_as_float(gb[q] & 0xffff0000u); }
                    float kdv[8];
#pragma unroll
                    for (int j = 0; j < 8; ++j) { const int kc = h * 64 + k0 + j; float z = b_a2[kc];
#pragma unroll
                        for (int r = 0; r < 16; ++r) z += glr[r] * w_a2[r * 256 + kc];
                        float v = (fminf(z, 0.f) - log1pf(expf(-fabsf(z)))) * (1.f / 16.f);
#pragma unroll
                        for (int d = 1; d < 64; d <<= 1) { const float t = __shfl_up(v, d); v += (lane >= d) ? t : 0.f; }
                        const float cl = __builtin_bit_cast(float, __builtin_amdgcn_readlane(__builtin_bit_cast(int, v), 63));
                        const unsigned gw_ = gkv[j >> 1]; const float gk = (j & 1) ? __uint_as_float(gw_ & 0xffff0000u) : __uint_as_float(gw_ << 16);
                        kdv[j] = gk * expf(cl - v);
                        if (lane == 0) DECAY[((size_t)bc * 4 + h) * 64 + k0 + j] = expf(cl); }
                    u32x4 w; w.x = pk2(kdv[0], kdv[1]); w.y = pk2(kdv[2], kdv[3]); w.z = pk2(kdv[4], kdv[5]); w.w = pk2(kdv[6], kdv[7]);
                    *(u32x4*)(kdt + gla::t_st<2>(lane, k0)) = w;
                }
                __syncthreads();
                {
                    const int kt = wave >> 2, vt = wave & 3; gla::f32x16 acc = {};
                    gla::s16x4 al[4], ah[4], bl[4], bh[4];
                    const int abase = tbase + kt * 512, bbase = tbase + vt * 512;
#define GLA_KS(ks) do { GLA_TRRD(al[ks], abase, 16384 + gla::t_rd_off<2>(0, ks, 0)); GLA_TRRD(ah[ks], abase, 16384 + gla::t_rd_off<2>(0, ks, 1)); GLA_TRRD(bl[ks], bbase, gla::t_rd_off<4>(0, ks, 0)); GLA_TRRD(bh[ks], bbase, gla::t_rd_off<4>(0, ks, 1)); } while (0)
                    GLA_KS(0); GLA_KS(1); GLA_KS(2); GLA_KS(3);
#undef GLA_KS
                    asm volatile("s_waitcnt lgkmcnt(0)" ::: "memory"); __builtin_amdgcn_sched_barrier(0);
#pragma unroll
                    for (int ks = 0; ks < 4; ++ks) acc = __builtin_amdgcn_mfma_f32_32x32x16_bf16((gla::bf16x8){al[ks][0], al[ks][1], al[ks][2], al[ks][3], ah[ks][0], ah[ks][1], ah[ks][2], ah[ks][3]},
                                                                                                 (gla::bf16x8){bl[ks][0], bl[ks][1], bl[ks][2], bl[ks][3], bh[ks][0], bh[ks][1], bh[ks][2], bh[ks][3]}, acc, 0, 0, 0);
                    float* dp = DST + (((size_t)bc * 4 + h) * 64 + kt * 32) * 128 + vt * 32 + r32;
#pragma unroll
                    for (int r = 0; r < 16; ++r) dp[(size_t)gla::crow(r, hi5) * 128] = acc[r];
                }
                __syncthreads();
            }
        }
    }
    SEAM(2);
    if (IN(3)) {
        if (tid < 256) for (int i = vcu * 256 + tid; i < 65536; i += G * 256) {
            const int v = i & 127, k = (i >> 7) & 63, h = (i >> 13) & 3, b = i >> 15; float s = 0.f;
            const float* dp = DST + (((size_t)b * NCH * 4 + h) * 64 + k) * 128 + v; const float* gp = DECAY + ((size_t)b * NCH * 4 + h) * 64 + k;
            bf16_t* sbp = STB + (((size_t)b * NCH * 4 + h) * 64 + k) * 128 + v;
            float d[8], g[8], dn[8], gn[8];
#pragma unroll
            for (int j = 0; j < 8; ++j) { d[j] = dp[(size_t)j * 32768]; g[j] = gp[(size_t)j * 256]; }
            for (int c0 = 0; c0 < NCH; c0 += 8) {
                const int cn = (c0 + 8 < NCH) ? c0 + 8 : c0;
#pragma unroll
                for (int j = 0; j < 8; ++j) { dn[j] = dp[(size_t)(cn + j) * 32768]; gn[j] = gp[(size_t)(cn + j) * 256]; }
#pragma unroll
                for (int j = 0; j < 8; ++j) { s = g[j] * s + d[j]; d[j] = s; }
#pragma unroll
                for (int j = 0; j < 8; ++j) sbp[(size_t)(c0 + j) * 32768] = f2bf(d[j]);
#pragma unroll
                for (int j = 0; j < 8; ++j) { d[j] = dn[j]; g[j] = gn[j]; } } }
        __syncthreads();
        {
            for (int pr = vcu; pr < 256; pr += G) {
                const int bh = pr >> 4, s16 = pr & 15, b = bh >> 3, h = bh & 7;
                att::BlockRef r0, r1;
                const bf16_t* Kh = K + (size_t)b * SEQ * att::KS + h * 96; const bf16_t* Vh = V + (size_t)b * SEQ * att::VS + h * 64;
                const int qb0 = 31 - s16, qb1 = s16;
                r0.Q = Q + ((size_t)b * SEQ + qb0 * 256) * att::QS + h * 96; r0.O = YA + ((size_t)b * SEQ + qb0 * 256) * att::OS + h * 64; r0.K = Kh; r0.KPE = KPE + (size_t)b * SEQ * 32; r0.V = Vh; r0.P0 = qb0 * 256;
                r1.Q = Q + ((size_t)b * SEQ + qb1 * 256) * att::QS + h * 96; r1.O = YA + ((size_t)b * SEQ + qb1 * 256) * att::OS + h * 64; r1.K = Kh; r1.KPE = KPE + (size_t)b * SEQ * 32; r1.V = Vh; r1.P0 = qb1 * 256;
                att::attn_block_dma(r0, (char*)lds);
                att::attn_block_dma(r1, (char*)lds);
            }
        }
    }
    SEAM(3);
    if (IN(4)) {
        const int r32 = lane & 31, hi5 = lane >> 5;
        unsigned char* stt = lds; float* part = (float*)(lds + 16384);
        const int lt = wave >> 2, vt = wave & 3;
        const int bbase = (int)(uintptr_t)lds + gla::t_rd_base(lane) + vt * 512;
        for (int unit = vcu; unit < 2 * NCH * 4; unit += G) {
            const int h = unit & 3, bc = unit >> 2, t0 = bc * 64;
            {   const int sr = tid >> 4, ch = tid & 15; const bf16_t* sp = STB + ((size_t)bc * 4 + h) * 64 * 128;
#pragma unroll
                for (int rr = 0; rr < 2; ++rr) { const int row = sr + 32 * rr; *(u32x4*)(stt + gla::t_st<4>(row, ch * 8)) = *(const u32x4*)(sp + row * 128 + ch * 8); } }
            gla::bf16x8 qa[4];
            { const bf16_t* qrow = PROJB + (size_t)(t0 + lt * 32 + r32) * PB_LD + PB_GQ + h * 64 + hi5 * 8;
#pragma unroll
              for (int ks = 0; ks < 4; ++ks) qa[ks] = *(const gla::bf16x8*)(qrow + ks * 16); }
            __syncthreads();
            gla::f32x16 acc = {};
            { gla::s16x4 bl[4], bh[4];
#define GLA_KS(ks) do { GLA_TRRD(bl[ks], bbase, gla::t_rd_off<4>(0, ks, 0)); GLA_TRRD(bh[ks], bbase, gla::t_rd_off<4>(0, ks, 1)); } while (0)
              GLA_KS(0); GLA_KS(1); GLA_KS(2); GLA_KS(3);
#undef GLA_KS
              asm volatile("s_waitcnt lgkmcnt(0)" ::: "memory"); __builtin_amdgcn_sched_barrier(0);
#pragma unroll
              for (int ks = 0; ks < 4; ++ks) acc = __builtin_amdgcn_mfma_f32_32x32x16_bf16(qa[ks], (gla::bf16x8){bl[ks][0], bl[ks][1], bl[ks][2], bl[ks][3], bh[ks][0], bh[ks][1], bh[ks][2], bh[ks][3]}, acc, 0, 0, 0); }
            float rs[16];
#pragma unroll
            for (int r = 0; r < 16; ++r) { acc[r] *= 0.125f; float s2 = acc[r] * acc[r];
                s2 += __builtin_bit_cast(float, __builtin_amdgcn_update_dpp(0, __builtin_bit_cast(int, s2), 0x128, 0xf, 0xf, false));
                s2 += __builtin_bit_cast(float, __builtin_amdgcn_update_dpp(0, __builtin_bit_cast(int, s2), 0x124, 0xf, 0xf, false));
                s2 += __builtin_bit_cast(float, __builtin_amdgcn_update_dpp(0, __builtin_bit_cast(int, s2), 0x122, 0xf, 0xf, false));
                s2 += __builtin_bit_cast(float, __builtin_amdgcn_update_dpp(0, __builtin_bit_cast(int, s2), 0x121, 0xf, 0xf, false));
                s2 += __shfl_xor(s2, 16); rs[r] = s2; }
            if (r32 == 0) {
#pragma unroll
                for (int r = 0; r < 16; ++r) part[(lt * 32 + gla::crow(r, hi5)) * 4 + vt] = rs[r]; }
            __syncthreads();
#pragma unroll
            for (int r = 0; r < 16; ++r) { const int l = lt * 32 + gla::crow(r, hi5); const f32x4 pp = *(const f32x4*)(part + l * 4);
                const float rn = rsqrtf(((pp[0] + pp[1]) + (pp[2] + pp[3])) * (1.f / 128.f) + EPS);
                const int v = vt * 32 + r32; const float go = bf2f(PROJB[(size_t)(t0 + l) * PB_LD + PB_GOUT + h * 128 + v]);
                const float silu = go * __builtin_amdgcn_rcpf(1.f + __expf(-go));
                YB[(size_t)(t0 + l) * 512 + h * 128 + v] = f2bf(acc[r] * rn * g_gla[h * 128 + v] * silu); }
            __syncthreads();
        }
    }
    SEAM(4);
    if (IN(5)) {
        pg8::Gemm g{YA, WA, YB, WB, 512, 512, M_, 1024, 512, 2}; pg8::StaticOrder S; S.init(g, G, (int)blockIdx.x);
        pg8::EpiMerge E{PROJB, MERGED}; pg8::gemm_phase<pg8::EpiMerge, pg8::StaticOrder, true>(ring, g, S, E);
    }
    SEAM(5);
    if (IN(6)) {
        pg8::Gemm g{MERGED, WOUT, nullptr, nullptr, DM, DM, M_, 1024, DM, 1}; pg8::StaticOrder S; S.init(g, G, (int)blockIdx.x);
        pg8::EpiX1 E{x, out, X1B, SSX1}; pg8::gemm_phase<pg8::EpiX1, pg8::StaticOrder, false>(ring, g, S, E);
    }
    SEAM(6);
    if (IN(7)) {
        pg8::Gemm g{X1B, WPQ, nullptr, nullptr, DM, DM, M_, 2048, DM, 1}; pg8::StaticOrder S; S.init(g, G, vcu); S.pair_mode = 1;
        pg8::EpiQP E{QP, SSX1}; pg8::gemm_phase<pg8::EpiQP, pg8::StaticOrder, true>(ring, g, S, E);
        asm volatile("s_waitcnt vmcnt(0)" ::: "memory"); __syncthreads();
    }
    if (IN(7)) {
        typedef short bf16x8_t __attribute__((ext_vector_type(8)));
        typedef float f32x16_t __attribute__((ext_vector_type(16)));
        const int r32 = lane & 31, hi = lane >> 5;
#define P8_SORTABLE(f) ({ const unsigned b_ = __float_as_uint(f); b_ ^ ((unsigned)((int)b_ >> 31) | 0x80000000u); })
#define P8_UNSORT(u) ({ const unsigned u_ = (u); __uint_as_float(u_ ^ (~(unsigned)((int)u_ >> 31) | 0x80000000u)); })
#define P8_CE(a, b) do { const unsigned hi_ = (a) > (b) ? (a) : (b), lo_ = (a) > (b) ? (b) : (a); (a) = hi_; (b) = lo_; } while (0)
#define P8_SORT16(x) do { P8_CE(x[0], x[1]); P8_CE(x[3], x[2]); P8_CE(x[4], x[5]); P8_CE(x[7], x[6]); P8_CE(x[8], x[9]); P8_CE(x[11], x[10]); P8_CE(x[12], x[13]); P8_CE(x[15], x[14]); P8_CE(x[0], x[2]); P8_CE(x[1], x[3]); P8_CE(x[6], x[4]); P8_CE(x[7], x[5]); P8_CE(x[8], x[10]); P8_CE(x[9], x[11]); P8_CE(x[14], x[12]); P8_CE(x[15], x[13]); P8_CE(x[0], x[1]); P8_CE(x[2], x[3]); P8_CE(x[5], x[4]); P8_CE(x[7], x[6]); P8_CE(x[8], x[9]); P8_CE(x[10], x[11]); P8_CE(x[13], x[12]); P8_CE(x[15], x[14]); P8_CE(x[0], x[4]); P8_CE(x[1], x[5]); P8_CE(x[2], x[6]); P8_CE(x[3], x[7]); P8_CE(x[12], x[8]); P8_CE(x[13], x[9]); P8_CE(x[14], x[10]); P8_CE(x[15], x[11]); P8_CE(x[0], x[2]); P8_CE(x[1], x[3]); P8_CE(x[4], x[6]); P8_CE(x[5], x[7]); P8_CE(x[10], x[8]); P8_CE(x[11], x[9]); P8_CE(x[14], x[12]); P8_CE(x[15], x[13]); P8_CE(x[0], x[1]); P8_CE(x[2], x[3]); P8_CE(x[4], x[5]); P8_CE(x[6], x[7]); P8_CE(x[9], x[8]); P8_CE(x[11], x[10]); P8_CE(x[13], x[12]); P8_CE(x[15], x[14]); P8_CE(x[0], x[8]); P8_CE(x[1], x[9]); P8_CE(x[2], x[10]); P8_CE(x[3], x[11]); P8_CE(x[4], x[12]); P8_CE(x[5], x[13]); P8_CE(x[6], x[14]); P8_CE(x[7], x[15]); P8_CE(x[0], x[4]); P8_CE(x[1], x[5]); P8_CE(x[2], x[6]); P8_CE(x[3], x[7]); P8_CE(x[8], x[12]); P8_CE(x[9], x[13]); P8_CE(x[10], x[14]); P8_CE(x[11], x[15]); P8_CE(x[0], x[2]); P8_CE(x[1], x[3]); P8_CE(x[4], x[6]); P8_CE(x[5], x[7]); P8_CE(x[8], x[10]); P8_CE(x[9], x[11]); P8_CE(x[12], x[14]); P8_CE(x[13], x[15]); P8_CE(x[0], x[1]); P8_CE(x[2], x[3]); P8_CE(x[4], x[5]); P8_CE(x[6], x[7]); P8_CE(x[8], x[9]); P8_CE(x[10], x[11]); P8_CE(x[12], x[13]); P8_CE(x[14], x[15]); } while (0)
#define P8_MERGE16(A, B, O) do { _Pragma("unroll") for (int i_ = 0; i_ < 16; ++i_) O[i_] = (A)[i_] > (B)[15 - i_] ? (A)[i_] : (B)[15 - i_]; \
        _Pragma("unroll") for (int s_ = 8; s_ >= 1; s_ >>= 1) _Pragma("unroll") for (int i_ = 0; i_ < 16; ++i_) if ((i_ & s_) == 0) P8_CE(O[i_], O[i_ + s_]); } while (0)
#define P8_INSERT(t, v) do { unsigned v_ = (v); _Pragma("unroll") for (int q_ = 0; q_ < 16; ++q_) { const unsigned a_ = t[q_] > v_ ? t[q_] : v_; v_ = t[q_] > v_ ? v_ : t[q_]; t[q_] = a_; } } while (0)
        for (int item = vcu; item < 256; item += G) {
            const int h = item & 7, tr = item >> 3;
            for (int c = tid; c < 2 * 128 * 16; c += 512) { const int p = c >> 11, row = (c >> 4) & 127, ch = c & 15;
                const u32x4 v = *(const u32x4*)(KEYS + ((size_t)(h * 2 + p) * 128 + row) * 128 + ch * 8);
                *(u32x4*)(lds + p * 32768 + row * 256 + ((ch * 16) ^ ((row & 7) << 4))) = v; }
            __syncthreads();
#pragma unroll 1
            for (int step = 0; step < 2; ++step) {
                const int m = tr * 512 + wave * 64 + step * 32 + r32;
                unsigned top[2][16];
#pragma unroll
                for (int p = 0; p < 2; ++p) {
                    bf16x8_t qf[8];
#pragma unroll
                    for (int ks = 0; ks < 8; ++ks) qf[ks] = *(const bf16x8_t*)(QP + (size_t)m * 2048 + (h * 2 + p) * 128 + ks * 16 + hi * 8);
                    f32x16_t acc[4];
#pragma unroll
                    for (int kt = 0; kt < 4; ++kt) { acc[kt] = f32x16_t{};
                        const int row = kt * 32 + r32; const unsigned char* rb = lds + p * 32768 + row * 256;
#pragma unroll
                        for (int ks = 0; ks < 8; ++ks) { const bf16x8_t a = *(const bf16x8_t*)(rb + (((2 * ks + hi) * 16) ^ ((row & 7) << 4)));
                            acc[kt] = __builtin_amdgcn_mfma_f32_32x32x16_bf16(a, qf[ks], acc[kt], 0, 0, 0); } }
                    unsigned xs[4][16];
#pragma unroll
                    for (int kt = 0; kt < 4; ++kt)
#pragma unroll
                        for (int r = 0; r < 16; ++r) { const unsigned base = 32 * kt + (r & 3) + 8 * (r >> 2);
                            xs[kt][r] = (P8_SORTABLE(acc[kt][r]) | 127u) ^ base; }
                    P8_SORT16(xs[0]); P8_SORT16(xs[1]); P8_SORT16(xs[2]); P8_SORT16(xs[3]);
                    unsigned m01[16], m23[16], t[16];
                    P8_MERGE16(xs[0], xs[1], m01); P8_MERGE16(xs[2], xs[3], m23); P8_MERGE16(m01, m23, t);
#pragma unroll
                    for (int i = 0; i < 16; ++i) t[i] ^= (unsigned)(hi << 2);
                    unsigned mm[16];
#pragma unroll
                    for (int i = 0; i < 16; ++i) { auto rr = __builtin_amdgcn_permlane32_swap(t[15 - i], t[15 - i], false, false); const unsigned pt = hi ? rr[0] : rr[1]; mm[i] = t[i] > pt ? t[i] : pt; }
#pragma unroll
                    for (int sft = 8; sft >= 1; sft >>= 1)
#pragma unroll
                        for (int i = 0; i < 16; ++i) if ((i & sft) == 0) { const unsigned a_ = mm[i] > mm[i + sft] ? mm[i] : mm[i + sft], b_ = mm[i] > mm[i + sft] ? mm[i + sft] : mm[i]; mm[i] = a_; mm[i + sft] = b_; }
#pragma unroll
                    for (int i = 0; i < 16; ++i) top[p][i] = mm[i];
                }
                float f0[16], f1[16];
#pragma unroll
                for (int i = 0; i < 16; ++i) { f0[i] = P8_UNSORT(top[0][i] & 0xFFFFFF80u); f1[i] = P8_UNSORT(top[1][i] & 0xFFFFFF80u); }
#define P8_CV(a, b) ((P8_SORTABLE(f0[a] + f1[b]) | 255u) ^ (unsigned)((a) * 16 + (b)))
                unsigned l0[16], x1[16], x2[16], x3[16], m1[16], m2[16], cb[16];
#pragma unroll
                for (int b = 0; b < 16; ++b) l0[b] = P8_CV(0, b);
#pragma unroll
                for (int b = 0; b < 8; ++b) x1[b] = P8_CV(1, b);
#pragma unroll
                for (int b = 0; b < 5; ++b) x1[8 + b] = P8_CV(2, b);
#pragma unroll
                for (int b = 0; b < 3; ++b) x1[13 + b] = P8_CV(3, b);
                x2[0] = P8_CV(3, 3);
#pragma unroll
                for (int b = 0; b < 3; ++b) x2[1 + b] = P8_CV(4, b);
#pragma unroll
                for (int b = 0; b < 2; ++b) { x2[4 + b] = P8_CV(5, b); x2[6 + b] = P8_CV(6, b); x2[8 + b] = P8_CV(7, b); }
                x2[10] = P8_CV(8, 0); x2[11] = P8_CV(9, 0); x2[12] = P8_CV(10, 0); x2[13] = P8_CV(11, 0); x2[14] = P8_CV(12, 0); x2[15] = P8_CV(13, 0);
                x3[0] = P8_CV(14, 0); x3[1] = P8_CV(15, 0);
#pragma unroll
                for (int i = 2; i < 16; ++i) x3[i] = 0u;
#undef P8_CV
                P8_SORT16(x1); P8_SORT16(x2);
                P8_MERGE16(l0, x1, m1); P8_MERGE16(x2, x3, m2); P8_MERGE16(m1, m2, cb);
                unsigned char* slot = lds + 65536 + wave * 2048 + lane * 32;
                { u32x4 w0, w1;
#define P8_IDX4(T, i) ((127u - (T[i] & 127u)) | ((127u - (T[(i) + 1] & 127u)) << 8) | ((127u - (T[(i) + 2] & 127u)) << 16) | ((127u - (T[(i) + 3] & 127u)) << 24))
                  w0.x = P8_IDX4(top[0], 0); w0.y = P8_IDX4(top[0], 4); w0.z = P8_IDX4(top[0], 8); w0.w = P8_IDX4(top[0], 12);
                  w1.x = P8_IDX4(top[1], 0); w1.y = P8_IDX4(top[1], 4); w1.z = P8_IDX4(top[1], 8); w1.w = P8_IDX4(top[1], 12);
#undef P8_IDX4
                  *(u32x4*)slot = w0; *(u32x4*)(slot + 16) = w1; }
                asm volatile("s_waitcnt lgkmcnt(0)" ::: "memory");
                float bv[16]; int be[16];
#pragma unroll
                for (int k = 0; k < 16; ++k) { const unsigned pos = (~cb[k]) & 255u; bv[k] = P8_UNSORT(cb[k] & 0xFFFFFF00u);
                    be[k] = (int)slot[pos >> 4] * 128 + (int)slot[16 + (pos & 15)]; }
                { const float b0 = bv[0];
#pragma unroll
                  for (int k = 0; k < 16; ++k) bv[k] = __expf(bv[k] - b0); }
                asm volatile("s_waitcnt lgkmcnt(0)" ::: "memory");
                if (hi == 0) { int* ep = EIDX + (size_t)m * 128 + 2 * h;
#pragma unroll
                    for (int kk = 0; kk < 8; ++kk) { u32x2 w; w.x = (unsigned)be[kk]; w.y = (unsigned)be[kk + 8]; *(u32x2*)(ep + kk * 16) = w; } }
                else { float* gp = EGATE + (size_t)m * 128 + 2 * h; float s2 = 0.f;
#pragma unroll
                    for (int k = 0; k < 16; ++k) s2 += bv[k];
                    const float inv = 1.f / s2;
#pragma unroll
                    for (int kk = 0; kk < 8; ++kk) { u32x2 w; w.x = __float_as_uint(bv[kk] * inv); w.y = __float_as_uint(bv[kk + 8] * inv); *(u32x2*)(gp + kk * 16) = w; } }
            }
            __syncthreads();
        }
#undef P8_SORTABLE
#undef P8_UNSORT
#undef P8_INSERT
#undef P8_CE
#undef P8_SORT16
#undef P8_MERGE16
    }
    SEAM(8);
#define UB(w, e) ((float)(((w) >> (8 * (e))) & 0xffu))
#define DPP_ADD(v, ctrl) v += __builtin_bit_cast(float, __builtin_amdgcn_update_dpp(0, __builtin_bit_cast(int, v), (ctrl), 0xf, 0xf, false))
    volatile unsigned* MISCW = (volatile unsigned*)(lds + MISC_OFF);
    const int x_nloc = (MK_N_LAUNCHES == 1) ? (int)MISCW[8] : G, x_nx = (MK_N_LAUNCHES == 1) ? (int)MISCW[9] : 1, x_rank = (MK_N_LAUNCHES == 1) ? (int)MISCW[10] : (int)blockIdx.x, x_ord = (MK_N_LAUNCHES == 1) ? (int)MISCW[11] : 0;
    if (IN(9)) {
        const int g = lane >> 3, c = lane & 7;
        const int tstep = x_nloc * NWAVES;
        for (int sl = x_ord; sl < 8; sl += x_nx) {
            const unsigned char* ub = UT + (size_t)sl * (16384 * 128) + 16 * c;
            const bf16_t* xbase = X1B + sl * 128 + 16 * c;
#define P9_IDX(I4, XA, XB, tt) do { const int t_ = (tt) < M_ ? (tt) : M_ - 1; const u32x4* ep_ = (const u32x4*)(EIDX + (size_t)t_ * 128 + g * 16); \
            I4[0] = ep_[0]; I4[1] = ep_[1]; I4[2] = ep_[2]; I4[3] = ep_[3]; XA = *(const u32x4*)(xbase + (size_t)t_ * DM); XB = *(const u32x4*)(xbase + (size_t)t_ * DM + 8); } while (0)
#define P9_ROWS(U, I4, hf) do { _Pragma("unroll") for (int i = 0; i < 8; ++i) U[i] = *(const u32x4*)(ub + (size_t)I4[2 * (hf) + (i >> 2)][i & 3] * 128); } while (0)
#define P9_HALF(U, hf) do { _Pragma("unroll") for (int i = 0; i < 8; ++i) { int a = __builtin_amdgcn_sdot4((int)xq[0], (int)U[i][0], 0, false); a = __builtin_amdgcn_sdot4((int)xq[1], (int)U[i][1], a, false); \
                a = __builtin_amdgcn_sdot4((int)xq[2], (int)U[i][2], a, false); a = __builtin_amdgcn_sdot4((int)xq[3], (int)U[i][3], a, false); \
                a += __builtin_amdgcn_update_dpp(0, a, 0xB1, 0xf, 0xf, false); a += __builtin_amdgcn_update_dpp(0, a, 0x4E, 0xf, 0xf, false); a += __builtin_amdgcn_update_dpp(0, a, 0x141, 0xf, 0xf, false); \
                z0 = (8 * (hf) + i == 2 * c) ? a : z0; z1 = (8 * (hf) + i == 2 * c + 1) ? a : z1; } } while (0)
            u32x4 iC[4], iN[4], iNN[4], xaC, xbC, xaN, xbN, xaNN, xbNN, uA[8], uB[8];
            int t = x_rank * NWAVES + wave;
            P9_IDX(iC, xaC, xbC, t); P9_IDX(iN, xaN, xbN, t + tstep); P9_ROWS(uA, iC, 0);
            for (; t < M_; t += tstep) {
                P9_ROWS(uB, iC, 1); P9_IDX(iNN, xaNN, xbNN, t + 2 * tstep);
                float xf[16];
#pragma unroll
                for (int q = 0; q < 4; ++q) { xf[2 * q] = __uint_as_float(xaC[q] << 16); xf[2 * q + 1] = __uint_as_float(xaC[q] & 0xffff0000u); xf[8 + 2 * q] = __uint_as_float(xbC[q] << 16); xf[8 + 2 * q + 1] = __uint_as_float(xbC[q] & 0xffff0000u); }
                float mx = 1e-30f;
#pragma unroll
                for (int j = 0; j < 16; ++j) mx = fmaxf(mx, fabsf(xf[j]));
                mx = fmaxf(mx, __builtin_bit_cast(float, __builtin_amdgcn_update_dpp(0, __builtin_bit_cast(int, mx), 0xB1, 0xf, 0xf, false)));
                mx = fmaxf(mx, __builtin_bit_cast(float, __builtin_amdgcn_update_dpp(0, __builtin_bit_cast(int, mx), 0x4E, 0xf, 0xf, false)));
                mx = fmaxf(mx, __builtin_bit_cast(float, __builtin_amdgcn_update_dpp(0, __builtin_bit_cast(int, mx), 0x141, 0xf, 0xf, false)));
                const float xinv = 127.f * __builtin_amdgcn_rcpf(mx), xsc = mx * (1.f / 127.f);
                unsigned xq[4];
#pragma unroll
                for (int q = 0; q < 4; ++q) { unsigned b = 0;
#pragma unroll
                    for (int e = 0; e < 4; ++e) { const int qi = (int)rintf(xf[4 * q + e] * xinv); b |= ((unsigned)qi & 0xffu) << (8 * e); }
                    xq[q] = b; }
                int z0 = 0, z1 = 0;
                P9_HALF(uA, 0);
                P9_ROWS(uA, iN, 0);
                P9_HALF(uB, 1);
                { u32x2 w; w.x = __float_as_uint((float)z0 * xsc); w.y = __float_as_uint((float)z1 * xsc); *(u32x2*)(ZP + ((size_t)sl * M_ + t) * 128 + g * 16 + 2 * c) = w; }
#pragma unroll
                for (int q = 0; q < 4; ++q) { iC[q] = iN[q]; iN[q] = iNN[q]; }
                xaC = xaN; xbC = xbN; xaN = xaNN; xbN = xbNN;
            }
#undef P9_HALF
#undef P9_IDX
#undef P9_ROWS
        }
    }
    SEAM(9);
    if (IN(10)) {
        for (int t = gw; t < M_; t += NGW) { const float r = rsqrtf(SSX1[t] * (1.f / DM) + EPS); float av[2]; float mx = 1e-30f;
#pragma unroll
            for (int v = 0; v < 2; ++v) { const int p = lane + 64 * v; const int e = EIDX[(size_t)t * 128 + p]; float zs[8];
#pragma unroll
                for (int j = 0; j < 8; ++j) zs[j] = ZP[((size_t)j * M_ + t) * 128 + p];
                float z = ((zs[0] + zs[1]) + (zs[2] + zs[3])) + ((zs[4] + zs[5]) + (zs[6] + zs[7]));
                z *= SU[e] * r;
                av[v] = 0.5f * z * (1.f + erff(z * 0.70710678118654752f)) * EGATE[(size_t)t * 128 + p] * SV[e];
                mx = fmaxf(mx, fabsf(av[v])); }
#pragma unroll
            for (int o = 1; o < 64; o <<= 1) mx = fmaxf(mx, __shfl_xor(mx, o));
            const float inv = 127.f / mx;
            CQ[(size_t)t * 128 + lane] = (signed char)(int)rintf(av[0] * inv); CQ[(size_t)t * 128 + 64 + lane] = (signed char)(int)rintf(av[1] * inv);
            if (lane == 0) CS[t] = mx * (1.f / 127.f); }
    }
    SEAM(10);
    if (IN(11)) {
        const int g = lane >> 3, c = lane & 7;
        const int tstep = x_nloc * NWAVES;
        for (int sl = x_ord; sl < 8; sl += x_nx) {
            const unsigned char* vb = VT + (size_t)sl * (16384 * 128) + 16 * c;
#define P11_IDX(I4, C4, tt) do { const int t_ = (tt) < M_ ? (tt) : M_ - 1; const u32x4* ep_ = (const u32x4*)(EIDX + (size_t)t_ * 128 + g * 16); \
            I4[0] = ep_[0]; I4[1] = ep_[1]; I4[2] = ep_[2]; I4[3] = ep_[3]; C4 = *(const u32x4*)(CQ + (size_t)t_ * 128 + g * 16); } while (0)
#define P11_ROWS(U, I4, hf) do { _Pragma("unroll") for (int i = 0; i < 8; ++i) U[i] = *(const u32x4*)(vb + (size_t)I4[2 * (hf) + (i >> 2)][i & 3] * 128); } while (0)
#define P11_BLK(U, b0, q, CW) do { const unsigned d0_ = U[b0][q], d1_ = U[(b0) + 1][q], d2_ = U[(b0) + 2][q], d3_ = U[(b0) + 3][q]; \
            const unsigned t0_ = __builtin_amdgcn_perm(d1_, d0_, 0x05010400u), t1_ = __builtin_amdgcn_perm(d1_, d0_, 0x07030602u), t2_ = __builtin_amdgcn_perm(d3_, d2_, 0x05010400u), t3_ = __builtin_amdgcn_perm(d3_, d2_, 0x07030602u); \
            acc[4 * (q)] = __builtin_amdgcn_sdot4((int)__builtin_amdgcn_perm(t2_, t0_, 0x05040100u), (int)(CW), acc[4 * (q)], false); \
            acc[4 * (q) + 1] = __builtin_amdgcn_sdot4((int)__builtin_amdgcn_perm(t2_, t0_, 0x07060302u), (int)(CW), acc[4 * (q) + 1], false); \
            acc[4 * (q) + 2] = __builtin_amdgcn_sdot4((int)__builtin_amdgcn_perm(t3_, t1_, 0x05040100u), (int)(CW), acc[4 * (q) + 2], false); \
            acc[4 * (q) + 3] = __builtin_amdgcn_sdot4((int)__builtin_amdgcn_perm(t3_, t1_, 0x07060302u), (int)(CW), acc[4 * (q) + 3], false); } while (0)
#define P11_HALF(U, C4, hf) do { _Pragma("unroll") for (int bb = 0; bb < 2; ++bb) { const unsigned cw_ = C4[2 * (hf) + bb]; \
            _Pragma("unroll") for (int q = 0; q < 4; ++q) P11_BLK(U, 4 * bb, q, cw_); } } while (0)
            u32x4 iC[4], iN[4], iNN[4], uA[8], uB[8], cC, cN, cNN;
            const int hi5 = lane >> 5, b3 = (lane >> 3) & 1;
            int t = x_rank * NWAVES + wave;
            P11_IDX(iC, cC, t); P11_IDX(iN, cN, t + tstep); P11_ROWS(uA, iC, 0);
            for (; t < M_; t += tstep) {
                float* op = out + (size_t)t * DM + sl * 128 + 16 * c + 4 * b3 + 8 * hi5;
                const f32x4 x1v = *(const f32x4*)op; const float cs = CS[t];
                P11_ROWS(uB, iC, 1); P11_IDX(iNN, cNN, t + 2 * tstep);
                int acc[16];
#pragma unroll
                for (int j = 0; j < 16; ++j) acc[j] = 0;
                P11_HALF(uA, cC, 0);
                P11_ROWS(uA, iN, 0);
                P11_HALF(uB, cC, 1);
                int w8[8];
#pragma unroll
                for (int j = 0; j < 8; ++j) { auto rr = __builtin_amdgcn_permlane32_swap((unsigned)acc[j], (unsigned)acc[j + 8], false, false); w8[j] = (int)rr[0] + (int)rr[1]; }
#pragma unroll
                for (int j = 0; j < 8; ++j) w8[j] += __shfl_xor(w8[j], 16);
                f32x4 o; float ss = 0.f;
#pragma unroll
                for (int j = 0; j < 4; ++j) { const int keep = b3 ? w8[j + 4] : w8[j]; const int give = b3 ? w8[j] : w8[j + 4];
                    const int tot = keep + __builtin_amdgcn_update_dpp(0, give, 0x128, 0xf, 0xf, false);
                    o[j] = x1v[j] + (float)tot * cs; ss += o[j] * o[j]; }
                if (((lane >> 4) & 1) == 0) *(f32x4*)op = o;
                DPP_ADD(ss, 0x128); DPP_ADD(ss, 0x124); DPP_ADD(ss, 0x122); DPP_ADD(ss, 0x121);
                { const float s0 = __builtin_bit_cast(float, __builtin_amdgcn_readlane(__builtin_bit_cast(int, ss), 0)), s1 = __builtin_bit_cast(float, __builtin_amdgcn_readlane(__builtin_bit_cast(int, ss), 32));
                  if (lane == 0) atomicAdd(SS2 + t, s0 + s1); }
#pragma unroll
                for (int q = 0; q < 4; ++q) { iC[q] = iN[q]; iN[q] = iNN[q]; }
                cC = cN; cN = cNN;
            }
#undef P11_BLK
#undef P11_HALF
#undef P11_IDX
#undef P11_ROWS
        }
    }
    SEAM(11);
    if (IN(12)) {
        for (int m = gw; m < M_; m += NGW) { const float r2 = rsqrtf(SS2[m] * (1.f / DM) + EPS); float* orow = out + (size_t)m * DM;
#pragma unroll
            for (int j = 0; j < 4; ++j) { const int cix = 4 * (lane + 64 * j); const f32x4 gg = *(const f32x4*)(g_final + cix); f32x4 o = *(const f32x4*)(orow + cix);
                o[0] *= r2 * gg[0]; o[1] *= r2 * gg[1]; o[2] *= r2 * gg[2]; o[3] *= r2 * gg[3]; *(f32x4*)(orow + cix) = o; } }
    }
#undef UB
#undef DPP_ADD
#undef IN
#undef SEAM
}

extern "C" void kernel_launch(void* const* d_in, const int* in_sizes, int n_in, void* d_out, int out_size, void* d_ws, size_t ws_size, hipStream_t stream) {
    static int grid = 0;
    if (grid == 0) {
        if (n_in != 20 || out_size != M_ * DM || ws_size < WS_END) { fprintf(stderr, "kernel_launch: unexpected shapes (n_in %d out %d ws %zu); nothing launched\n", n_in, out_size, ws_size); grid = -1; return; }
        int dev = 0, cus = 0;
        if (hipGetDevice(&dev) != hipSuccess || hipDeviceGetAttribute(&cus, hipDeviceAttributeMultiprocessorCount, dev) != hipSuccess) { grid = -1; return; }
        if (hipFuncSetAttribute((const void*)fwd, hipFuncAttributeMaxDynamicSharedMemorySize, LDS_BYTES) != hipSuccess) { fprintf(stderr, "kernel_launch: hipFuncSetAttribute failed\n"); grid = -1; return; }
        int per_cu = 0;
        if (hipOccupancyMaxActiveBlocksPerMultiprocessor(&per_cu, (const void*)fwd, NWAVES * 64, LDS_BYTES) != hipSuccess || per_cu < 1) fprintf(stderr, "kernel_launch: occupancy query reports %d\n", per_cu);
        (void)hipGetLastError();
        grid = cus;
    }
    if (grid < 0) return;
    (void)hipMemsetAsync((char*)d_ws + WS_CTL, 0, CTL_ZERO_BYTES, stream);
    Args a; memset(&a, 0, sizeof(a));
    for (int i = 0; i < 20; ++i) a.in[i] = d_in[i];
    a.out = (float*)d_out; a.ws = (unsigned char*)d_ws;
    if (MK_N_LAUNCHES == 1) { a.ph_lo = 0; a.ph_hi = N_PHASES; hipLaunchKernelGGL(fwd, dim3(grid), dim3(NWAVES * 64), LDS_BYTES, stream, a); }
    else for (int p = 0; p < N_PHASES; ++p) { a.ph_lo = p; a.ph_hi = p + 1; hipLaunchKernelGGL(fwd, dim3(grid), dim3(NWAVES * 64), LDS_BYTES, stream, a); }
}
```

Baseline: 1.163 ms.

## Split attention waves into two staggered softmax/MMA schedules and scope pointer decls

The attention inner loop now runs two different instruction orders depending on wave index. Waves 0-3 keep the original score→PV→softmax order, while waves 4-7 run the softmax of the previous tile before computing new scores. The aim is to stagger MFMA and VALU/transcendental work across waves so the matrix and vector units overlap instead of all waves contending for the same unit at once. Separately, the large block of pointer declarations is moved into a macro that is expanded inside each phase, likely to shorten live ranges and reduce scalar register pressure. This adds code size and risks divergent barrier timing between the two wave groups.

```diff
diff --git a/kernel.hip b/kernel.hip
--- a/kernel.hip
+++ b/kernel.hip
@@ -536,29 +536,43 @@
     asm volatile("s_waitcnt vmcnt(0) lgkmcnt(0)" ::: "memory");
     DMA_TILE(0); DMA_TILE(1);
     WAITV(3); BAR();
-    f32x16 pA0, pA1, pB0, pB1; float mnA, mnB, alA, alB; bf16x8 pa0, pa1, pa2, pa3;
-    DMA_TILE(2);
-    qkt_pipe(pA0, pA1, kbase0, koff, qaddr, negm);
-    MASKT(pA0, pA1, 0); partialSM_rel(pA0, pA1, m_reg, negm, alA);
-    WAITV(3); BAR();
-#define STEP(PX0, PX1, mnX, alX, PY0, PY1, alY, t) do { \
-        if ((t) + 2 < NT) DMA_TILE((t) + 2); \
-        SBAR(); { VFrag f0_, f1_; const int vb_ = vb0 + (((t) - 1) & 3) * SHM_V; \
-        qkt_pipe(PX0, PX1, kbase0 + ((t) % 3) * SHM_K, koff, qaddr, negm); SBAR(); pv_issue(f0_, vb_, 0); pv_issue(f1_, vb_, 512);     \
+    f32x16 pA0, pA1, pB0, pB1; float alA, alB; bf16x8 pa0, pa1, pa2, pa3;
+#define SCORES(PX0, PX1, t) do { int ks_ = kbase0 + ((t) % 3) * SHM_K; asm volatile("" : "+s"(ks_));     \
+        qkt_pipe(PX0, PX1, ks_, koff, qaddr, negm); } while (0)
+#define TAIL_PV(PY0, PY1, alY, t1) do { VFrag f0_, f1_; int vs_ = ((t1) & 3) * SHM_V; asm volatile("" : "+s"(vs_)); const int vb_ = vb0 + vs_; pv_issue(f0_, vb_, 0); pv_issue(f1_, vb_, 512);     \
         finishSM_direct(PY0, PY1, alY, l_reg, pa0, pa1, pa2, pa3); SBAR(); \
-        asm volatile("s_waitcnt lgkmcnt(0)" ::: "memory"); SBAR(); pv_mma(o[0], f0_, pa0, pa1, pa2, pa3); pv_mma(o[1], f1_, pa0, pa1, pa2, pa3); } \
-        MASKT(PX0, PX1, (t)); partialSM_rel(PX0, PX1, m_reg, negm, alX); \
-        if ((t) + 2 < NT) { WAITV(3); } else { WAITV(0); } BAR(); \
-        RESC(alX); } while (0)
-    for (int t = 1; t + 1 < NT; t += 2) {
-        STEP(pB0, pB1, mnB, alB, pA0, pA1, alA, t);
-        STEP(pA0, pA1, mnA, alA, pB0, pB1, alB, t + 1);
-    }
-    SBAR(); qkt_pipe(pB0, pB1, kbase0 + ((NT - 1) % 3) * SHM_K, koff, qaddr, negm);
-    finishSM_direct(pA0, pA1, alA, l_reg, pa0, pa1, pa2, pa3); SBAR();
-    pv_tile<0>(o, vb0 + ((NT - 2) & 3) * SHM_V, pa0, pa1, pa2, pa3);
-    MASKT(pB0, pB1, NT - 1); partialSM_rel(pB0, pB1, m_reg, negm, alB); RESC(alB);
-    finishSM_direct(pB0, pB1, alB, l_reg, pa0, pa1, pa2, pa3); SBAR(); pv_tile<0>(o, vb0 + ((NT - 1) & 3) * SHM_V, pa0, pa1, pa2, pa3);
+        asm volatile("s_waitcnt lgkmcnt(0)" ::: "memory"); SBAR(); pv_mma(o[0], f0_, pa0, pa1, pa2, pa3); pv_mma(o[1], f1_, pa0, pa1, pa2, pa3); } while (0)
+#define HEAD_SM(PX0, PX1, alX, t) do { MASKT(PX0, PX1, (t)); partialSM_rel(PX0, PX1, m_reg, negm, alX); } while (0)
+#define END_STEP(t) do { if ((t) + 2 < NT) { WAITV(3); } else { WAITV(0); } BAR(); } while (0)
+    if (wid < 4) {
+        DMA_TILE(2);
+        SCORES(pA0, pA1, 0); HEAD_SM(pA0, pA1, alA, 0);
+        WAITV(3); BAR();
+#define STEP_A(PX0, PX1, alX, PY0, PY1, alY, t) do { \
+            if ((t) + 2 < NT) DMA_TILE((t) + 2); \
+            SBAR(); SCORES(PX0, PX1, (t)); SBAR(); TAIL_PV(PY0, PY1, alY, (t) - 1); HEAD_SM(PX0, PX1, alX, (t)); \
+            END_STEP(t); RESC(alX); } while (0)
+        for (int t = 1; t + 1 < NT; t += 2) { STEP_A(pB0, pB1, alB, pA0, pA1, alA, t); STEP_A(pA0, pA1, alA, pB0, pB1, alB, t + 1); }
+#undef STEP_A
+        SBAR(); SCORES(pB0, pB1, NT - 1); SBAR(); TAIL_PV(pA0, pA1, alA, NT - 2);
+        HEAD_SM(pB0, pB1, alB, NT - 1); RESC(alB); TAIL_PV(pB0, pB1, alB, NT - 1);
+    } else {
+        DMA_TILE(2);
+        SCORES(pA0, pA1, 0);
+        WAITV(3); BAR();
+#define STEP_B(PX0, PX1, PY0, PY1, alY, t) do { \
+            if ((t) + 2 < NT) DMA_TILE((t) + 2); \
+            SBAR(); HEAD_SM(PY0, PY1, alY, (t) - 1); RESC(alY); SBAR(); SCORES(PX0, PX1, (t)); SBAR(); TAIL_PV(PY0, PY1, alY, (t) - 1); \
+            END_STEP(t); } while (0)
+        for (int t = 1; t + 1 < NT; t += 2) { STEP_B(pB0, pB1, pA0, pA1, alA, t); STEP_B(pA0, pA1, pB0, pB1, alB, t + 1); }
+#undef STEP_B
+        SBAR(); HEAD_SM(pA0, pA1, alA, NT - 2); RESC(alA); SBAR(); SCORES(pB0, pB1, NT - 1); SBAR(); TAIL_PV(pA0, pA1, alA, NT - 2);
+        HEAD_SM(pB0, pB1, alB, NT - 1); RESC(alB); TAIL_PV(pB0, pB1, alB, NT - 1);
+    }
+#undef SCORES
+#undef TAIL_PV
+#undef HEAD_SM
+#undef END_STEP
     if (hi == 0) li_l[r32] = l_reg; asm volatile("s_waitcnt lgkmcnt(0)" ::: "memory");
     float rli[16];
 #pragma unroll
@@ -577,7 +591,6 @@
 #undef BAR
 #undef RESC
 #undef MASKT
-#undef STEP
 }
 #undef ROWK
 #undef ROWV
@@ -731,28 +744,27 @@
 }
 typedef __bf16 bf2_t __attribute__((ext_vector_type(2)));
 __device__ __forceinline__ float dot2_bf16(unsigned a, unsigned b, float acc) { return __builtin_amdgcn_fdot2_f32_bf16(__builtin_bit_cast(bf2_t, a), __builtin_bit_cast(bf2_t, b), acc, false); }
+#define DECL_PTRS const float* x = (const float*)args.in[0]; const int* positions = (const int*)args.in[1]; \
+    const float* g_mix = (const float*)args.in[2]; const float* w_in = (const float*)args.in[3]; const float* g_q_lat = (const float*)args.in[4]; const float* w_qb = (const float*)args.in[5]; \
+    const float* g_kv_lat = (const float*)args.in[6]; const float* w_kvb = (const float*)args.in[7]; const float* w_a2 = (const float*)args.in[8]; const float* b_a2 = (const float*)args.in[9]; \
+    const float* g_gla = (const float*)args.in[10]; const float* w_branch_a = (const float*)args.in[11]; const float* w_branch_b = (const float*)args.in[12]; const float* w_out = (const float*)args.in[13]; \
+    const float* g_ffn = (const float*)args.in[14]; const float* w_peer_q = (const float*)args.in[15]; const float* sub_keys = (const float*)args.in[16]; const float* peer_u = (const float*)args.in[17]; \
+    const float* peer_v = (const float*)args.in[18]; const float* g_final = (const float*)args.in[19]; \
+    float* out = args.out; \
+    float* SSQ = (float*)(ws + WS_SSQ); float* SSKV = (float*)(ws + WS_SSKV); float* SSX1 = (float*)(ws + WS_SSX1); float* COS = (float*)(ws + WS_COS); float* SIN = (float*)(ws + WS_SIN); \
+    float* DECAY = (float*)(ws + WS_DECAY); \
+    bf16_t* WIN = (bf16_t*)(ws + WS_WIN); bf16_t* WQB = (bf16_t*)(ws + WS_WQB); bf16_t* WKVB = (bf16_t*)(ws + WS_WKVB); bf16_t* WA = (bf16_t*)(ws + WS_WA); bf16_t* WB = (bf16_t*)(ws + WS_WB); \
+    bf16_t* WOUT = (bf16_t*)(ws + WS_WOUT); bf16_t* WPQ = (bf16_t*)(ws + WS_WPQ); bf16_t* KEYS = (bf16_t*)(ws + WS_KEYS); \
+    bf16_t* PROJB = (bf16_t*)(ws + WS_PROJB); bf16_t* PROJA = (bf16_t*)(ws + WS_PROJA); bf16_t* XN = (bf16_t*)(ws + WS_XN); \
+    bf16_t* Q = (bf16_t*)(ws + WS_Q); bf16_t* K = (bf16_t*)(ws + WS_K); bf16_t* KPE = (bf16_t*)(ws + WS_KPE); float* DST = out; bf16_t* V = (bf16_t*)((unsigned char*)out + 32 * MiB); bf16_t* STB = (bf16_t*)((unsigned char*)out + 48 * MiB); \
+    bf16_t* YA = (bf16_t*)(ws + WS_YA); bf16_t* YB = (bf16_t*)(ws + WS_YB); bf16_t* MERGED = (bf16_t*)(ws + WS_MERGED); bf16_t* X1B = (bf16_t*)(ws + WS_X1B); bf16_t* QP = (bf16_t*)(ws + WS_QP); \
+    int* EIDX = (int*)(ws + WS_EIDX); float* EGATE = (float*)(ws + WS_EGATE); unsigned char* UT = ws + WS_UT; unsigned char* VT = ws + WS_VT; float* SU = (float*)(ws + WS_SU); float* SV = (float*)(ws + WS_SV); float* SS2 = (float*)(ws + WS_SS2); float* ZP = (float*)(ws + WS_ZP); float* CS = (float*)(ws + WS_C128); signed char* CQ = (signed char*)(ws + WS_CB);
 __global__ void __launch_bounds__(NWAVES * 64, 2) fwd(Args args) {
     extern __shared__ __attribute__((aligned(16))) unsigned char lds[];
     const int tid = threadIdx.x, lane = tid & 63, wave = __builtin_amdgcn_readfirstlane(tid >> 6);
     const int G = gridDim.x; int vcu; { const int bx = blockIdx.x; vcu = (G % 8 == 0) ? (bx % 8) * (G / 8) + bx / 8 : bx; }
     const int gw = vcu * NWAVES + wave, NGW = G * NWAVES, gtid = vcu * 512 + tid, NT = G * 512;
     unsigned char* ws = args.ws;
-    const float* x = (const float*)args.in[0]; const int* positions = (const int*)args.in[1];
-    const float* g_mix = (const float*)args.in[2]; const float* w_in = (const float*)args.in[3]; const float* g_q_lat = (const float*)args.in[4]; const float* w_qb = (const float*)args.in[5];
-    const float* g_kv_lat = (const float*)args.in[6]; const float* w_kvb = (const float*)args.in[7]; const float* w_a2 = (const float*)args.in[8]; const float* b_a2 = (const float*)args.in[9];
-    const float* g_gla = (const float*)args.in[10]; const float* w_branch_a = (const float*)args.in[11]; const float* w_branch_b = (const float*)args.in[12]; const float* w_out = (const float*)args.in[13];
-    const float* g_ffn = (const float*)args.in[14]; const float* w_peer_q = (const float*)args.in[15]; const float* sub_keys = (const float*)args.in[16]; const float* peer_u = (const float*)args.in[17];
-    const float* peer_v = (const float*)args.in[18]; const float* g_final = (const float*)args.in[19];
-    float* out = args.out;
-    float* SSQ = (float*)(ws + WS_SSQ); float* SSKV = (float*)(ws + WS_SSKV); float* SSX1 = (float*)(ws + WS_SSX1); float* COS = (float*)(ws + WS_COS); float* SIN = (float*)(ws + WS_SIN);
-    float* DECAY = (float*)(ws + WS_DECAY);
-    bf16_t* WIN = (bf16_t*)(ws + WS_WIN); bf16_t* WQB = (bf16_t*)(ws + WS_WQB); bf16_t* WKVB = (bf16_t*)(ws + WS_WKVB); bf16_t* WA = (bf16_t*)(ws + WS_WA); bf16_t* WB = (bf16_t*)(ws + WS_WB);
-    bf16_t* WOUT = (bf16_t*)(ws + WS_WOUT); bf16_t* WPQ = (bf16_t*)(ws + WS_WPQ); bf16_t* KEYS = (bf16_t*)(ws + WS_KEYS);
-    bf16_t* PROJB = (bf16_t*)(ws + WS_PROJB); bf16_t* PROJA = (bf16_t*)(ws + WS_PROJA); bf16_t* XN = (bf16_t*)(ws + WS_XN);
-    bf16_t* Q = (bf16_t*)(ws + WS_Q); bf16_t* K = (bf16_t*)(ws + WS_K); bf16_t* KPE = (bf16_t*)(ws + WS_KPE); float* DST = out; bf16_t* V = (bf16_t*)((unsigned char*)out + 32 * MiB); bf16_t* STB = (bf16_t*)((unsigned char*)out + 48 * MiB);
-    bf16_t* YA = (bf16_t*)(ws + WS_YA); bf16_t* YB = (bf16_t*)(ws + WS_YB); bf16_t* MERGED = (bf16_t*)(ws + WS_MERGED); bf16_t* X1B = (bf16_t*)(ws + WS_X1B); bf16_t* QP = (bf16_t*)(ws + WS_QP);
-    int* EIDX = (int*)(ws + WS_EIDX); float* EGATE = (float*)(ws + WS_EGATE); unsigned char* UT = ws + WS_UT; unsigned char* VT = ws + WS_VT; float* SU = (float*)(ws + WS_SU); float* SV = (float*)(ws + WS_SV); float* SS2 = (float*)(ws + WS_SS2); float* ZP = (float*)(ws + WS_ZP); float* CS = (float*)(ws + WS_C128); signed char* CQ = (signed char*)(ws + WS_CB);
-
     for (int u = tid; u < (LDS_BYTES - LDSCTL_OFF) / 4; u += NWAVES * 64) ((unsigned*)(lds + LDSCTL_OFF))[u] = 0u;
     __syncthreads();
     XcdBarrier bar; bar.bar = (unsigned*)(ws + WS_CTL) + CW_BAR; bar.x = 0; bar.st = nullptr;
@@ -762,7 +774,7 @@
 #define SEAM(k) do { if (MK_N_LAUNCHES == 1) { if (IN(k) && IN((k) + 1)) xcd_barrier(bar); } } while (0)
     PG8_LAS unsigned char* ring = (PG8_LAS unsigned char*)lds;
 
-    if (IN(0)) {
+    if (IN(0)) { DECL_PTRS
         for (int i = gtid; i < 4 * M_; i += NT) SSQ[i] = 0.f;
         float* scr = (float*)(lds + wave * 16384);
         constexpr int I_WIN = 16 * (NPROJ / 32), I_QB = 6 * 24, I_KVB = 4 * 32, I_A = 8 * 32, I_OUT = 16 * 32, I_PQ = 16 * 64;
@@ -800,7 +812,7 @@
     }
     SEAM(0);
     if (MK_N_LAUNCHES == 1 && IN(0) && IN(1)) { if (tid == 0) { unsigned ord = 0; for (unsigned j = 0; j < 16; ++j) if (j < bar.x && xb_ld(&bar.bar[XB_XCNT(j)]) > 0u) ++ord; bar.st[3] = ord; } __syncthreads(); }
-    if (IN(1)) {
+    if (IN(1)) { DECL_PTRS
         pg8::Gemm g{XN, WIN, nullptr, nullptr, DM, DM, M_, NPROJ, DM, 1}; pg8::StaticOrder S; S.init(g, G, (int)blockIdx.x);
         pg8::EpiProj E{PROJB, PROJA, SSQ, SSKV};
         pg8::gemm_phase<pg8::EpiProj, pg8::StaticOrder, true>(ring, g, S, E);
@@ -809,7 +821,7 @@
               if (row < 16384) quant_rows2<0>(peer_u, g_ffn, UT, SU, row, lane); else quant_rows2<0>(peer_v, nullptr, VT, SV, row - 16384, lane); } }
     }
     SEAM(1);
-    if (IN(2)) {
+    if (IN(2)) { DECL_PTRS
         { pg8::Gemm g{PROJA + PA_QLAT, WQB, nullptr, nullptr, PA_LD, 384, M_, 768, 384, 1}; pg8::StaticOrder S; S.init(g, G, (int)blockIdx.x);
           pg8::EpiQ E{Q, SSQ, COS, SIN}; pg8::gemm_phase<pg8::EpiQ, pg8::StaticOrder, true>(ring, g, S, E); }
         { pg8::Gemm g{PROJA + PA_KVLAT, WKVB, nullptr, nullptr, PA_LD, 256, M_, 1024, 256, 1}; pg8::StaticOrder S; S.init(g, G, (int)blockIdx.x);
@@ -873,7 +885,7 @@
         }
     }
     SEAM(2);
-    if (IN(3)) {
+    if (IN(3)) { DECL_PTRS
         if (tid < 256) for (int i = vcu * 256 + tid; i < 65536; i += G * 256) {
             const int v = i & 127, k = (i >> 7) & 63, h = (i >> 13) & 3, b = i >> 15; float s = 0.f;
             const float* dp = DST + (((size_t)b * NCH * 4 + h) * 64 + k) * 128 + v; const float* gp = DECAY + ((size_t)b * NCH * 4 + h) * 64 + k;
@@ -906,7 +918,7 @@
         }
     }
     SEAM(3);
-    if (IN(4)) {
+    if (IN(4)) { DECL_PTRS
         const int r32 = lane & 31, hi5 = lane >> 5;
         unsigned char* stt = lds; float* part = (float*)(lds + 16384);
         const int lt = wave >> 2, vt = wave & 3;
@@ -951,22 +963,22 @@
         }
     }
     SEAM(4);
-    if (IN(5)) {
+    if (IN(5)) { DECL_PTRS
         pg8::Gemm g{YA, WA, YB, WB, 512, 512, M_, 1024, 512, 2}; pg8::StaticOrder S; S.init(g, G, (int)blockIdx.x);
         pg8::EpiMerge E{PROJB, MERGED}; pg8::gemm_phase<pg8::EpiMerge, pg8::StaticOrder, true>(ring, g, S, E);
     }
     SEAM(5);
-    if (IN(6)) {
+    if (IN(6)) { DECL_PTRS
         pg8::Gemm g{MERGED, WOUT, nullptr, nullptr, DM, DM, M_, 1024, DM, 1}; pg8::StaticOrder S; S.init(g, G, (int)blockIdx.x);
         pg8::EpiX1 E{x, out, X1B, SSX1}; pg8::gemm_phase<pg8::EpiX1, pg8::StaticOrder, false>(ring, g, S, E);
     }
     SEAM(6);
-    if (IN(7)) {
+    if (IN(7)) { DECL_PTRS
         pg8::Gemm g{X1B, WPQ, nullptr, nullptr, DM, DM, M_, 2048, DM, 1}; pg8::StaticOrder S; S.init(g, G, vcu); S.pair_mode = 1;
         pg8::EpiQP E{QP, SSX1}; pg8::gemm_phase<pg8::EpiQP, pg8::StaticOrder, true>(ring, g, S, E);
         asm volatile("s_waitcnt vmcnt(0)" ::: "memory"); __syncthreads();
     }
-    if (IN(7)) {
+    if (IN(7)) { DECL_PTRS
         typedef short bf16x8_t __attribute__((ext_vector_type(8)));
         typedef float f32x16_t __attribute__((ext_vector_type(16)));
         const int r32 = lane & 31, hi = lane >> 5;
@@ -1085,7 +1097,7 @@
 #define DPP_ADD(v, ctrl) v += __builtin_bit_cast(float, __builtin_amdgcn_update_dpp(0, __builtin_bit_cast(int, v), (ctrl), 0xf, 0xf, false))
     volatile unsigned* MISCW = (volatile unsigned*)(lds + MISC_OFF);
     const int x_nloc = (MK_N_LAUNCHES == 1) ? (int)MISCW[8] : G, x_nx = (MK_N_LAUNCHES == 1) ? (int)MISCW[9] : 1, x_rank = (MK_N_LAUNCHES == 1) ? (int)MISCW[10] : (int)blockIdx.x, x_ord = (MK_N_LAUNCHES == 1) ? (int)MISCW[11] : 0;
-    if (IN(9)) {
+    if (IN(9)) { DECL_PTRS
         const int g = lane >> 3, c = lane & 7;
         const int tstep = x_nloc * NWAVES;
         for (int sl = x_ord; sl < 8; sl += x_nx) {
@@ -1134,7 +1146,7 @@
         }
     }
     SEAM(9);
-    if (IN(10)) {
+    if (IN(10)) { DECL_PTRS
         for (int t = gw; t < M_; t += NGW) { const float r = rsqrtf(SSX1[t] * (1.f / DM) + EPS); float av[2]; float mx = 1e-30f;
 #pragma unroll
             for (int v = 0; v < 2; ++v) { const int p = lane + 64 * v; const int e = EIDX[(size_t)t * 128 + p]; float zs[8];
@@ -1151,7 +1163,7 @@
             if (lane == 0) CS[t] = mx * (1.f / 127.f); }
     }
     SEAM(10);
-    if (IN(11)) {
+    if (IN(11)) { DECL_PTRS
         const int g = lane >> 3, c = lane & 7;
         const int tstep = x_nloc * NWAVES;
         for (int sl = x_ord; sl < 8; sl += x_nx) {
@@ -1206,7 +1218,7 @@
         }
     }
     SEAM(11);
-    if (IN(12)) {
+    if (IN(12)) { DECL_PTRS
         for (int m = gw; m < M_; m += NGW) { const float r2 = rsqrtf(SS2[m] * (1.f / DM) + EPS); float* orow = out + (size_t)m * DM;
 #pragma unroll
             for (int j = 0; j < 4; ++j) { const int cix = 4 * (lane + 64 * j); const f32x4 gg = *(const f32x4*)(g_final + cix); f32x4 o = *(const f32x4*)(orow + cix);
```

Measured after the change: 1.126 ms. 1.03x faster.
